# Kernel optimization log

Measured on AMD Instinct MI355X. Metric: run time of the kernel, lower is better.

## Reference

```python
"""One inference step of a 1-layer hybrid streaming encoder (Griffin-style parallel branches).

Layer (per layer l < DEPTH):
  xn = RMSNorm(x)
  [x_rnn | x_pool | gate_logits] = xn @ w_in        (one combined input projection)
  branch A: causal depthwise conv (width 4) -> RG-LRU (block-diagonal gates, per-token scan)
  branch B: multi-scale causal trailing-mean pooling (windows 2,4,8,16 on 4 channel groups),
            minus the token, per-group linear map, per-channel scale
  merged = sigmoid(g_A) * (A @ w_br_lru) + sigmoid(g_B) * (B @ w_br_pool)
  x = x + merged @ w_out
  x = x + ConvFFN(RMSNorm(x))    (up-projection -> causal depthwise conv width 3 -> GeGLU -> down)
final RMSNorm.

Inputs:
  x_prompt (BATCH, SEQ, D_MODEL)           first SEQ frames of new streams (positions 0..SEQ-1)
  x_sample (DEC_BATCH, DEC_SEQ, D_MODEL)   next frames of running streams (positions PAST_LEN..)
  state_lru_h    (DEPTH, DEC_BATCH, D_RNN)                 RG-LRU hidden state
  state_lru_conv (DEPTH, DEC_BATCH, LRU_CONV-1, D_RNN)     last 3 RG-LRU conv input rows
  state_pool     (DEPTH, DEC_BATCH, POOL_HIST, D_POOL)     last 15 pooling input rows
  state_ffn_conv (DEPTH, DEC_BATCH, FFN_CONV-1, 2*D_FF)    last 2 up-projected FFN rows
  followed by the weights (leading DEPTH axis per layer, norm_final shared).
Output tuple:
  (y_prompt (BATCH, SEQ, D_MODEL), y_sample (DEC_BATCH, DEC_SEQ, D_MODEL),
   new_lru_h_prompt (DEPTH, BATCH, D_RNN), new_lru_conv_prompt (DEPTH, BATCH, 3, D_RNN),
   new_pool_prompt (DEPTH, BATCH, 15, D_POOL), new_ffn_conv_prompt (DEPTH, BATCH, 2, 2*D_FF),
   new_lru_h_sample (DEPTH, DEC_BATCH, D_RNN), new_lru_conv_sample (DEPTH, DEC_BATCH, 3, D_RNN),
   new_pool_sample (DEPTH, DEC_BATCH, 15, D_POOL), new_ffn_conv_sample (DEPTH, DEC_BATCH, 2, 2*D_FF))
"""
import jax, jax.numpy as jnp
from jax import lax

D_MODEL = 1024
BATCH = 8
SEQ = 4096
DEPTH = 1
DEC_BATCH = 16
DEC_SEQ = 16
PAST_LEN = 2048

D_RNN = D_MODEL
N_LRU_BLOCKS = 16
LRU_BLOCK = D_RNN // N_LRU_BLOCKS
LRU_CONV = 4
LRU_C = 8.0
D_POOL = D_MODEL
POOL_WINDOWS = (2, 4, 8, 16)
N_POOL_GROUPS = len(POOL_WINDOWS)
POOL_GROUP = D_POOL // N_POOL_GROUPS
POOL_HIST = max(POOL_WINDOWS) - 1
N_BRANCH = 2
D_IN = D_RNN + D_POOL + N_BRANCH * D_MODEL
D_FF = 3 * D_MODEL
FFN_CONV = 3
EPS = 1e-6


def rmsnorm(x, g):
    xf = x.astype(jnp.float32)
    y = xf * lax.rsqrt(jnp.mean(xf * xf, axis=-1, keepdims=True) + EPS)
    return (y * g.astype(jnp.float32)).astype(x.dtype)


def causal_dwconv(x, prev, w, b):
    width = w.shape[0]
    t_len = x.shape[1]
    buf = jnp.concatenate([prev.astype(x.dtype), x], axis=1)
    y = buf[:, 0:t_len] * w[0]
    for k in range(1, width):
        y = y + buf[:, k:k + t_len] * w[k]
    return y + b, buf[:, -(width - 1):]


def rg_lru(u, h0, w_a, b_a, w_x, b_x, lam):
    bsz, t_len, _ = u.shape
    ub = u.reshape(bsz, t_len, N_LRU_BLOCKS, LRU_BLOCK)
    r = jax.nn.sigmoid(jnp.einsum('btnc,ncd->btnd', ub, w_a).reshape(bsz, t_len, D_RNN) + b_a)
    i = jax.nn.sigmoid(jnp.einsum('btnc,ncd->btnd', ub, w_x).reshape(bsz, t_len, D_RNN) + b_x)
    log_a = (-LRU_C * r.astype(jnp.float32)) * jax.nn.softplus(-lam.astype(jnp.float32))
    a = jnp.exp(log_a)
    mult = jnp.sqrt(-jnp.expm1(2.0 * log_a))
    b = mult * (i * u).astype(jnp.float32)
    b = b.at[:, 0].add(a[:, 0] * h0.astype(jnp.float32))

    def combine(left, right):
        a1, b1 = left
        a2, b2 = right
        return a1 * a2, a2 * b1 + b2

    _, h = lax.associative_scan(combine, (a, b), axis=1)
    return h.astype(u.dtype), h[:, -1]


def multiscale_pool(p, prev, offset, w_pool, scale):
    bsz, t_len, _ = p.shape
    buf = jnp.concatenate([prev.astype(p.dtype), p], axis=1)
    buf_f = buf.astype(jnp.float32)
    cs = jnp.concatenate([jnp.zeros((bsz, 1, D_POOL), jnp.float32), jnp.cumsum(buf_f, axis=1)], axis=1)
    end = cs[:, POOL_HIST + 1:]
    pos = offset + jnp.arange(t_len)
    outs = []
    for g, w in enumerate(POOL_WINDOWS):
        sl = slice(g * POOL_GROUP, (g + 1) * POOL_GROUP)
        start = POOL_HIST + 1 - w
        s = end[..., sl] - cs[:, start:start + t_len, sl]
        cnt = jnp.minimum(pos + 1, w).astype(jnp.float32)[None, :, None]
        outs.append(s / cnt)
    pooled = (jnp.concatenate(outs, axis=-1) - p.astype(jnp.float32)).astype(p.dtype)
    pooled = pooled.reshape(bsz, t_len, N_POOL_GROUPS, POOL_GROUP)
    y = jnp.einsum('btgc,gcd->btgd', pooled, w_pool).reshape(bsz, t_len, D_POOL) * scale
    return y, buf[:, -POOL_HIST:]


def conv_ffn(xn, prev, w_up, w_conv, b_conv, w_down):
    h = xn @ w_up
    h, new_buf = causal_dwconv(h, prev, w_conv, b_conv)
    g, v = h[..., :D_FF], h[..., D_FF:]
    return (jax.nn.gelu(g) * v) @ w_down, new_buf


def trunk_layer(x, h0, lru_buf, pool_buf, ffn_buf, offset,
                norm_mix, w_in, conv_lru_w, conv_lru_b, w_ra, b_ra, w_ix, b_ix, lru_lambda,
                w_pool, pool_scale, w_br_lru, w_br_pool, w_out,
                norm_ffn, w_up, conv_ffn_w, conv_ffn_b, w_down):
    bsz, t_len, _ = x.shape
    xn = rmsnorm(x, norm_mix)
    z = xn @ w_in
    x_rnn = z[..., :D_RNN]
    x_pool = z[..., D_RNN:D_RNN + D_POOL]
    gate_logits = z[..., D_RNN + D_POOL:].reshape(bsz, t_len, N_BRANCH, D_MODEL)
    u, new_lru_buf = causal_dwconv(x_rnn, lru_buf, conv_lru_w, conv_lru_b)
    h, h_last = rg_lru(u, h0, w_ra, b_ra, w_ix, b_ix, lru_lambda)
    pp, new_pool_buf = multiscale_pool(x_pool, pool_buf, offset, w_pool, pool_scale)
    gates = jax.nn.sigmoid(gate_logits)
    merged = gates[:, :, 0] * (h @ w_br_lru) + gates[:, :, 1] * (pp @ w_br_pool)
    x = x + merged @ w_out
    f, new_ffn_buf = conv_ffn(rmsnorm(x, norm_ffn), ffn_buf, w_up, conv_ffn_w, conv_ffn_b, w_down)
    x = x + f
    return x, h_last, new_lru_buf, new_pool_buf, new_ffn_buf


def run_stack(x, st_h, st_lru, st_pool, st_ffn, offset, layer_w, norm_final):
    hs, lrus, pools, ffns = [], [], [], []
    for l in range(DEPTH):
        x, h_last, lb, pb, fb = trunk_layer(x, st_h[l], st_lru[l], st_pool[l], st_ffn[l], offset,
                                           *[w[l] for w in layer_w])
        hs.append(h_last)
        lrus.append(lb)
        pools.append(pb)
        ffns.append(fb)
    return (rmsnorm(x, norm_final), jnp.stack(hs), jnp.stack(lrus), jnp.stack(pools), jnp.stack(ffns))


def setup_inputs(seed: int = 0) -> dict:
    key = jax.random.key(seed)
    ks = jax.random.split(key, 32)

    def nrm(k, shape, scale):
        return jax.random.normal(k, shape, jnp.float32) * scale

    u_lam = jax.random.uniform(ks[12], (DEPTH, D_RNN), jnp.float32, 0.9, 0.999)
    return {
        'x_prompt': nrm(ks[0], (BATCH, SEQ, D_MODEL), 1.0),
        'x_sample': nrm(ks[1], (DEC_BATCH, DEC_SEQ, D_MODEL), 1.0),
        'state_lru_h': nrm(ks[2], (DEPTH, DEC_BATCH, D_RNN), 0.5),
        'state_lru_conv': nrm(ks[3], (DEPTH, DEC_BATCH, LRU_CONV - 1, D_RNN), 1.0),
        'state_pool': nrm(ks[4], (DEPTH, DEC_BATCH, POOL_HIST, D_POOL), 1.0),
        'state_ffn_conv': nrm(ks[5], (DEPTH, DEC_BATCH, FFN_CONV - 1, 2 * D_FF), 1.0),
        'norm_mix': 1.0 + nrm(ks[6], (DEPTH, D_MODEL), 0.02),
        'w_in': nrm(ks[7], (DEPTH, D_MODEL, D_IN), D_MODEL ** -0.5),
        'conv_lru_w': nrm(ks[8], (DEPTH, LRU_CONV, D_RNN), 0.5),
        'conv_lru_b': nrm(ks[9], (DEPTH, D_RNN), 0.02),
        'w_ra': nrm(ks[10], (DEPTH, N_LRU_BLOCKS, LRU_BLOCK, LRU_BLOCK), LRU_BLOCK ** -0.5),
        'b_ra': nrm(ks[11], (DEPTH, D_RNN), 0.02),
        'w_ix': nrm(ks[13], (DEPTH, N_LRU_BLOCKS, LRU_BLOCK, LRU_BLOCK), LRU_BLOCK ** -0.5),
        'b_ix': nrm(ks[14], (DEPTH, D_RNN), 0.02),
        'lru_lambda': jnp.log(u_lam) - jnp.log1p(-u_lam),
        'w_pool': nrm(ks[15], (DEPTH, N_POOL_GROUPS, POOL_GROUP, POOL_GROUP), POOL_GROUP ** -0.5),
        'pool_scale': 1.0 + nrm(ks[16], (DEPTH, D_POOL), 0.02),
        'w_br_lru': nrm(ks[17], (DEPTH, D_RNN, D_MODEL), D_RNN ** -0.5),
        'w_br_pool': nrm(ks[18], (DEPTH, D_POOL, D_MODEL), D_POOL ** -0.5),
        'w_out': nrm(ks[19], (DEPTH, D_MODEL, D_MODEL), D_MODEL ** -0.5),
        'norm_ffn': 1.0 + nrm(ks[20], (DEPTH, D_MODEL), 0.02),
        'w_up': nrm(ks[21], (DEPTH, D_MODEL, 2 * D_FF), D_MODEL ** -0.5),
        'conv_ffn_w': nrm(ks[22], (DEPTH, FFN_CONV, 2 * D_FF), 0.5),
        'conv_ffn_b': nrm(ks[23], (DEPTH, 2 * D_FF), 0.02),
        'w_down': nrm(ks[24], (DEPTH, D_FF, D_MODEL), D_FF ** -0.5),
        'norm_final': 1.0 + nrm(ks[25], (D_MODEL,), 0.02),
    }


def reference(x_prompt, x_sample, state_lru_h, state_lru_conv, state_pool, state_ffn_conv,
              norm_mix, w_in, conv_lru_w, conv_lru_b, w_ra, b_ra, w_ix, b_ix, lru_lambda,
              w_pool, pool_scale, w_br_lru, w_br_pool, w_out,
              norm_ffn, w_up, conv_ffn_w, conv_ffn_b, w_down, norm_final):
    layer_w = (norm_mix, w_in, conv_lru_w, conv_lru_b, w_ra, b_ra, w_ix, b_ix, lru_lambda,
               w_pool, pool_scale, w_br_lru, w_br_pool, w_out,
               norm_ffn, w_up, conv_ffn_w, conv_ffn_b, w_down)
    dt = x_prompt.dtype
    p_h0 = jnp.zeros((DEPTH, BATCH, D_RNN), jnp.float32)
    p_lru0 = jnp.zeros((DEPTH, BATCH, LRU_CONV - 1, D_RNN), dt)
    p_pool0 = jnp.zeros((DEPTH, BATCH, POOL_HIST, D_POOL), dt)
    p_ffn0 = jnp.zeros((DEPTH, BATCH, FFN_CONV - 1, 2 * D_FF), dt)
    y_prompt, p_h, p_lru, p_pool, p_ffn = run_stack(x_prompt, p_h0, p_lru0, p_pool0, p_ffn0, 0,
                                                    layer_w, norm_final)
    y_sample, s_h, s_lru, s_pool, s_ffn = run_stack(x_sample, state_lru_h, state_lru_conv, state_pool,
                                                    state_ffn_conv, PAST_LEN, layer_w, norm_final)
    return (y_prompt, y_sample, p_h, p_lru, p_pool, p_ffn, s_h, s_lru, s_pool, s_ffn)
```

## Files before the change

kernel.hip:

```cpp
#include <hip/hip_runtime.h>
#include <cstdio>
#include <cstdint>
#define MK_ONE_LAUNCH 1
namespace pg8 {
#define PG8_LAS __attribute__((address_space(3)))
typedef unsigned short bf16_t;
typedef short bf16x8 __attribute__((ext_vector_type(8)));
typedef float f32x4 __attribute__((ext_vector_type(4)));
typedef unsigned u32x4 __attribute__((ext_vector_type(4)));
typedef unsigned u32x2 __attribute__((ext_vector_type(2)));
constexpr int BM = 256, BK = 64, HALF = 128, HTB = HALF * BK * 2  , STAGE_BYTES = 8 * HTB, NXCD = 8, WGM = 8;

__host__ __device__ __forceinline__ int lds_byte(int r, int c) { const int st = (r >> 4) * 2 + (c >> 5), rr = r & 15, cc = c & 31, ob = rr * 64 + cc * 2; return st * 1024 + (ob ^ (((ob >> 9) & 1) << 5)); }
__host__ __device__ __forceinline__ void stage_rc(int b, int& R, int& C) { const int st = b / 1024, sb = b % 1024, swz = sb ^ (((sb >> 9) & 1) << 5); R = (st >> 1) * 16 + swz / 64; C = (st & 1) * 32 + (swz % 64) / 2; }
__host__ __device__ __forceinline__ int perm32(int rho) { const int n = rho >> 4, i = rho & 15; return 8 * (i >> 2) + 4 * n + (i & 3); }
__host__ __device__ __forceinline__ int amap_row(int R) { return 128 * (R >> 6) + 8 * (R & 15) + ((R >> 4) & 3); }

struct Unit { int pm, pn; };
struct Gemm { const bf16_t* A; const bf16_t* Bt; int K, lda, ldb; };

struct StaticOrder {
    int nM, nN, nwg, G, c;
    __host__ __device__ void init(int M, int N, int G_, int c_) { nM = M / BM; nN = N / BM; nwg = nM * nN; G = G_; c = c_; }
    __host__ __device__ bool next(int i, Unit& u) const {
        const long L = (long)i * G + c; if (L >= nwg) return false;
        int wgid = (int)L; { const int q = nwg / NXCD, r = nwg % NXCD, xcd = wgid % NXCD, off = wgid / NXCD; wgid = (xcd < r ? xcd * (q + 1) : r * (q + 1) + (xcd - r) * q) + off; }
        const int nig = WGM * nN, gid = wgid / nig, fm = gid * WGM, gsz = (nM - fm) < WGM ? (nM - fm) : WGM;
        u.pm = fm + ((wgid % nig) % gsz); u.pn = (wgid % nig) / gsz; return true;
    }
    __device__ __forceinline__ void a_ready(const Unit&) const {}
    __device__ __forceinline__ void done(const Unit&) const {}
};
struct StripOrder {
    int pm0, pn, cnt;
    __device__ __forceinline__ bool next(int i, Unit& u) const { if (i >= cnt) return false; u.pm = pm0 + i; u.pn = pn; return true; }
    __device__ __forceinline__ void a_ready(const Unit&) const {}
    __device__ __forceinline__ void done(const Unit&) const {}
};

__device__ __forceinline__ unsigned cvt_pk_bf16(float lo, float hi) { unsigned r; asm volatile("v_cvt_pk_bf16_f32 %0, %1, %2" : "=v"(r) : "v"(lo), "v"(hi)); return r; }

template <class Epi, class Sched, bool ALIGN_EPI = false, bool SP2 = false>
__device__ __forceinline__ void gemm_phase(PG8_LAS unsigned char* lds, const Gemm g, const Sched& S, const Epi& E) {
    const int tid = threadIdx.x, wid = __builtin_amdgcn_readfirstlane(tid >> 6), lane = tid & 63, wr = wid >> 2, wc = wid & 3, fr = lane & 15, fq = lane >> 4;
    const int K = g.K, nt = K / BK;
    unsigned voffA[2], voffB[2];
#pragma unroll
    for (int i = 0; i < 2; ++i) { int R, C; stage_rc(tid * 16 + i * 8192, R, C); const int Rb = Epi::PERM ? ((R & ~31) + perm32(R & 31)) : R; const int Ra = Epi::AMAP ? amap_row(R) : R;
        voffA[i] = (unsigned)(Ra * g.lda + C) * 2u; voffB[i] = (unsigned)(Rb * g.ldb + C) * 2u; }
    const size_t kstep = (size_t)(BK * 2);
    const size_t hstepA = Epi::AMAP ? (size_t)4 * g.lda * 2 : (size_t)HALF * g.lda * 2;
    const size_t hstepB = (size_t)HALF * g.ldb * 2;
    const size_t tstepA = (size_t)BM * g.lda * 2, tstepB = (size_t)BM * g.ldb * 2;
    const unsigned ldsw = (unsigned)wid * 1024u;
    const int aoff = lds_byte(wr * 64 + fr, fq * 8), boff = lds_byte(wc * 32 + fr, fq * 8);
#define PG8_SA(b, h) (((b) * 2 + (h)) * HTB)
#define PG8_SB(b, h) ((4 + (b) * 2 + (h)) * HTB)
#define PG8_STAGE(bufoff, gbase, voff) do { _Pragma("unroll") for (int _i = 0; _i < 2; ++_i) \
        __builtin_amdgcn_global_load_lds((const unsigned*)((const char*)(gbase) + (voff)[_i]), (PG8_LAS unsigned*)(lds + (bufoff) + ldsw + _i * 8192), 16, 0, 0); } while (0)
#define PG8_LDA(dst, b, h) do { _Pragma("unroll") for (int m = 0; m < 4; ++m) _Pragma("unroll") for (int k = 0; k < 2; ++k) dst[m][k] = *(const PG8_LAS bf16x8*)(lds + PG8_SA(b, h) + aoff + m * 2048 + k * 1024); } while (0)
#define PG8_LDB(dst, b, h) do { _Pragma("unroll") for (int n = 0; n < 2; ++n) _Pragma("unroll") for (int k = 0; k < 2; ++k) dst[n][k] = *(const PG8_LAS bf16x8*)(lds + PG8_SB(b, h) + boff + n * 2048 + k * 1024); } while (0)
#define PG8_MMA(ai, bj, At, Bt) do { __builtin_amdgcn_s_setprio(1); _Pragma("unroll") for (int m = 0; m < 4; ++m) _Pragma("unroll") for (int n = 0; n < 2; ++n) _Pragma("unroll") for (int k = 0; k < 2; ++k) \
        acc[ai][bj][m][n] = __builtin_amdgcn_mfma_f32_16x16x32_bf16(Bt[n][k], At[m][k], acc[ai][bj][m][n], 0, 0, 0); __builtin_amdgcn_s_setprio(0); } while (0)
#define PG8_WAIT_V(n) asm volatile("s_waitcnt vmcnt(" #n ")" ::: "memory")
#define PG8_WAIT_L(n) asm volatile("s_waitcnt lgkmcnt(" #n ")" ::: "memory")
#define PG8_BAR __builtin_amdgcn_s_barrier()
#define PG8_SCHED __builtin_amdgcn_sched_barrier(0)
    Unit cur, nxt; int ui = 0;
    if (!S.next(0, cur)) return;
    f32x4 acc[2][2][4][2];
#pragma unroll
    for (int a = 0; a < 2; ++a)
#pragma unroll
        for (int b = 0; b < 2; ++b)
#pragma unroll
            for (int m = 0; m < 4; ++m)
#pragma unroll
                for (int n = 0; n < 2; ++n) acc[a][b][m][n] = (f32x4){0.f, 0.f, 0.f, 0.f};
    bf16x8 At[4][2], B0[2][2], B1[2][2];
    const char* cA = (const char*)g.A + (size_t)cur.pm * tstepA; const char* cB = (const char*)g.Bt + (size_t)cur.pn * tstepB;
    S.a_ready(cur);
    if constexpr (SP2) {
        PG8_STAGE(PG8_SB(0, 0), cB, voffB); PG8_STAGE(PG8_SB(0, 1), cB + hstepB, voffB); PG8_STAGE(PG8_SA(0, 0), cA, voffA); PG8_STAGE(PG8_SA(0, 1), cA + hstepA, voffA);
        if (wr == 1) PG8_BAR;
        PG8_WAIT_V(2); PG8_BAR;
        PG8_STAGE(PG8_SB(1, 0), cB + kstep, voffB); PG8_STAGE(PG8_SA(1, 0), cA + kstep, voffA); PG8_STAGE(PG8_SB(1, 1), cB + hstepB + kstep, voffB);
        PG8_WAIT_V(6); PG8_BAR;
    } else {
        PG8_STAGE(PG8_SB(0, 0), cB, voffB); PG8_STAGE(PG8_SA(0, 0), cA, voffA); PG8_STAGE(PG8_SB(0, 1), cB + hstepB, voffB); PG8_STAGE(PG8_SA(0, 1), cA + hstepA, voffA);
        if (wr == 1) PG8_BAR;
        PG8_WAIT_V(4); PG8_BAR;
        PG8_STAGE(PG8_SB(1, 0), cB + kstep, voffB); PG8_STAGE(PG8_SA(1, 0), cA + kstep, voffA); PG8_STAGE(PG8_SB(1, 1), cB + hstepB + kstep, voffB);
        PG8_WAIT_V(6); PG8_BAR;
    }
    for (;;) {
        const bool has_next = S.next(ui + 1, nxt);
        const char* nA = has_next ? (const char*)g.A + (size_t)nxt.pm * tstepA : cA; const char* nB = has_next ? (const char*)g.Bt + (size_t)nxt.pn * tstepB : cB;
        for (int t = 0; t < nt; t += 2) {
            const bool last = (t == nt - 2);
            const char* a1 = cA + (size_t)(t + 1) * kstep;
            const char* a2 = last ? nA : cA + (size_t)(t + 2) * kstep; const char* b2 = last ? nB : cB + (size_t)(t + 2) * kstep;
            const char* a3 = a2 + kstep; const char* b3 = b2 + kstep;
            if (last && has_next) S.a_ready(nxt);
            if constexpr (Epi::MID) { if (t == (nt >> 1)) E.template mid<2, 2>(acc, cur, 0, 0, wr, wc, fr, fq); }
            if constexpr (SP2) {
            PG8_LDB(B0, 0, 0); PG8_LDB(B1, 0, 1); PG8_SCHED; PG8_LDA(At, 0, 0); PG8_STAGE(PG8_SA(1, 1), a1 + hstepA, voffA);
            PG8_WAIT_V(8); PG8_WAIT_L(0); PG8_BAR; PG8_MMA(0, 0, At, B0); PG8_MMA(0, 1, At, B1); PG8_BAR; PG8_SCHED;
            PG8_LDA(At, 0, 1); PG8_STAGE(PG8_SB(0, 0), b2, voffB); PG8_STAGE(PG8_SB(0, 1), b2 + hstepB, voffB); PG8_STAGE(PG8_SA(0, 0), a2, voffA);
            PG8_WAIT_V(8); PG8_WAIT_L(0); PG8_BAR; PG8_MMA(1, 0, At, B0); PG8_MMA(1, 1, At, B1); PG8_BAR; PG8_SCHED;
            PG8_LDB(B0, 1, 0); PG8_LDB(B1, 1, 1); PG8_SCHED; PG8_LDA(At, 1, 0); PG8_STAGE(PG8_SA(0, 1), a2 + hstepA, voffA);
            PG8_WAIT_V(8); PG8_WAIT_L(0); PG8_BAR; PG8_MMA(0, 0, At, B0); PG8_MMA(0, 1, At, B1); PG8_BAR; PG8_SCHED;
            PG8_LDA(At, 1, 1); PG8_STAGE(PG8_SB(1, 0), b3, voffB); PG8_STAGE(PG8_SB(1, 1), b3 + hstepB, voffB); PG8_STAGE(PG8_SA(1, 0), a3, voffA);
            PG8_WAIT_V(8); PG8_WAIT_L(0); PG8_BAR; PG8_MMA(1, 0, At, B0); PG8_MMA(1, 1, At, B1); PG8_BAR; PG8_SCHED;
            } else {
            PG8_LDB(B0, 0, 0); PG8_SCHED; PG8_LDA(At, 0, 0); PG8_STAGE(PG8_SA(1, 1), a1 + hstepA, voffA);
            PG8_WAIT_L(8); PG8_BAR; PG8_WAIT_L(0); PG8_MMA(0, 0, At, B0); PG8_BAR; PG8_SCHED;
            PG8_LDB(B1, 0, 1); PG8_STAGE(PG8_SB(0, 0), b2, voffB);
            PG8_BAR; PG8_WAIT_L(0); PG8_MMA(0, 1, At, B1); PG8_BAR;
            PG8_LDA(At, 0, 1); PG8_STAGE(PG8_SA(0, 0), a2, voffA);
            PG8_BAR; PG8_WAIT_L(0); PG8_MMA(1, 0, At, B0); PG8_BAR; PG8_SCHED;
            PG8_STAGE(PG8_SB(0, 1), b2 + hstepB, voffB);
            PG8_WAIT_V(6); PG8_BAR; PG8_MMA(1, 1, At, B1); PG8_BAR;
            PG8_LDB(B0, 1, 0); PG8_SCHED; PG8_LDA(At, 1, 0); PG8_STAGE(PG8_SA(0, 1), a2 + hstepA, voffA);
            PG8_WAIT_L(8); PG8_BAR; PG8_WAIT_L(0); PG8_MMA(0, 0, At, B0); PG8_BAR; PG8_SCHED;
            PG8_LDB(B1, 1, 1); PG8_STAGE(PG8_SB(1, 0), b3, voffB);
            PG8_BAR; PG8_WAIT_L(0); PG8_MMA(0, 1, At, B1); PG8_BAR;
            PG8_LDA(At, 1, 1); PG8_STAGE(PG8_SA(1, 0), a3, voffA);
            PG8_BAR; PG8_WAIT_L(0); PG8_MMA(1, 0, At, B0); PG8_BAR; PG8_SCHED;
            PG8_STAGE(PG8_SB(1, 1), b3 + hstepB, voffB);
            PG8_WAIT_V(6); PG8_BAR; PG8_MMA(1, 1, At, B1); PG8_BAR;
            }
        }
        if constexpr (ALIGN_EPI) { if (wr == 0) PG8_BAR; }
        E.template run<2, 2>(acc, cur, 0, 0, wr, wc, fr, fq); S.done(cur);
        if (!has_next) break;
#pragma unroll
        for (int a = 0; a < 2; ++a)
#pragma unroll
            for (int b = 0; b < 2; ++b)
#pragma unroll
                for (int m = 0; m < 4; ++m)
#pragma unroll
                    for (int n = 0; n < 2; ++n) acc[a][b][m][n] = (f32x4){0.f, 0.f, 0.f, 0.f};
        cur = nxt; cA = nA; cB = nB; ++ui;
        if constexpr (ALIGN_EPI) { if (wr == 1) PG8_BAR; }
    }
    PG8_WAIT_V(0);
    if constexpr (!ALIGN_EPI) { if (wr == 0) PG8_BAR; }
    PG8_BAR;
#undef PG8_SA
#undef PG8_SB
#undef PG8_STAGE
#undef PG8_LDA
#undef PG8_LDB
#undef PG8_MMA
#undef PG8_WAIT_V
#undef PG8_WAIT_L
#undef PG8_BAR
#undef PG8_SCHED
}

template <int NB, class Epi>
__device__ __forceinline__ void sub_gemm(PG8_LAS unsigned char* lds, const Gemm g, int pm, int pn, int ai0, int bj0, const Epi& E) {
    int tid_ = threadIdx.x; asm volatile("" : "+v"(tid_));
    const int tid = tid_, wid = __builtin_amdgcn_readfirstlane(tid >> 6), lane = tid & 63, wr = wid >> 2, wc = wid & 3, fr = lane & 15, fq = lane >> 4;
    const int nt = g.K / BK;
    unsigned voffA[2], voffB[2];
#pragma unroll
    for (int i = 0; i < 2; ++i) { int R, C; stage_rc(tid * 16 + i * 8192, R, C); const int Rb = Epi::PERM ? ((R & ~31) + perm32(R & 31)) : R;
        voffA[i] = (unsigned)(R * g.lda + C) * 2u; voffB[i] = (unsigned)(Rb * g.ldb + C) * 2u; }
    const size_t kstep = (size_t)(BK * 2), hstepB = (size_t)HALF * g.ldb * 2;
    const unsigned ldsw = (unsigned)wid * 1024u;
    const int aoff = lds_byte(wr * 64 + fr, fq * 8), boff = lds_byte(wc * 32 + fr, fq * 8);
    const char* cA = (const char*)g.A + ((size_t)pm * BM + (size_t)ai0 * HALF) * g.lda * 2; const char* cB = (const char*)g.Bt + ((size_t)pn * BM + (size_t)bj0 * HALF) * g.ldb * 2;
#define SG_BUF(b, j) ((b) * 3 * HTB + (j) * HTB)
#define SG_STAGE(bufoff, gbase, voff) do { _Pragma("unroll") for (int _i = 0; _i < 2; ++_i) \
        __builtin_amdgcn_global_load_lds((const unsigned*)((const char*)(gbase) + (voff)[_i]), (PG8_LAS unsigned*)(lds + (bufoff) + ldsw + _i * 8192), 16, 0, 0); } while (0)
    f32x4 acc[1][NB][4][2];
#pragma unroll
    for (int b = 0; b < NB; ++b)
#pragma unroll
        for (int m = 0; m < 4; ++m)
#pragma unroll
            for (int n = 0; n < 2; ++n) acc[0][b][m][n] = (f32x4){0.f, 0.f, 0.f, 0.f};
    SG_STAGE(SG_BUF(0, 0), cA, voffA);
#pragma unroll
    for (int j = 0; j < NB; ++j) SG_STAGE(SG_BUF(0, 1 + j), cB + j * hstepB, voffB);
#pragma unroll 1
    for (int t = 0; t < nt; ++t) {
        const int cur = t & 1;
        if constexpr (Epi::MID) { if (t == (nt >> 1)) E.template mid<1, NB>(acc, Unit{pm, pn}, ai0 * HALF, bj0 * HALF, wr, wc, fr, fq); }
        if (t + 1 < nt) {
            SG_STAGE(SG_BUF(cur ^ 1, 0), cA + (size_t)(t + 1) * kstep, voffA);
#pragma unroll
            for (int j = 0; j < NB; ++j) SG_STAGE(SG_BUF(cur ^ 1, 1 + j), cB + j * hstepB + (size_t)(t + 1) * kstep, voffB);
            if constexpr (NB == 1) asm volatile("s_waitcnt vmcnt(4)" ::: "memory"); else asm volatile("s_waitcnt vmcnt(6)" ::: "memory");
        } else asm volatile("s_waitcnt vmcnt(0)" ::: "memory");
        __builtin_amdgcn_s_barrier();
        bf16x8 At[4][2], Bf[NB][2][2];
#pragma unroll
        for (int m = 0; m < 4; ++m)
#pragma unroll
            for (int k = 0; k < 2; ++k) At[m][k] = *(const PG8_LAS bf16x8*)(lds + SG_BUF(cur, 0) + aoff + m * 2048 + k * 1024);
#pragma unroll
        for (int j = 0; j < NB; ++j)
#pragma unroll
            for (int n = 0; n < 2; ++n)
#pragma unroll
                for (int k = 0; k < 2; ++k) Bf[j][n][k] = *(const PG8_LAS bf16x8*)(lds + SG_BUF(cur, 1 + j) + boff + n * 2048 + k * 1024);
        asm volatile("s_waitcnt lgkmcnt(0)" ::: "memory"); __builtin_amdgcn_sched_barrier(0);
#pragma unroll
        for (int j = 0; j < NB; ++j)
#pragma unroll
            for (int m = 0; m < 4; ++m)
#pragma unroll
                for (int n = 0; n < 2; ++n)
#pragma unroll
                    for (int k = 0; k < 2; ++k) acc[0][j][m][n] = __builtin_amdgcn_mfma_f32_16x16x32_bf16(Bf[j][n][k], At[m][k], acc[0][j][m][n], 0, 0, 0);
        __builtin_amdgcn_s_barrier();
    }
    E.template run<1, NB>(acc, Unit{pm, pn}, ai0 * HALF, bj0 * HALF, wr, wc, fr, fq);
#undef SG_BUF
#undef SG_STAGE
}
}
constexpr int NWAVES = 8;
constexpr int DM = 1024, NBATCH = 8, SEQ = 4096, SBATCH = 16, SSEQ = 16, PAST = 2048;
constexpr int MP = NBATCH * SEQ, MS = SBATCH * SSEQ, M = MP + MS, NTILE = M / 256, STILE = MP / 256;
constexpr int DIN = 4096, DFF = 3072, DUP = 6144;
constexpr float EPS = 1e-6f;
constexpr size_t OFF_Y = 0, OFF_HP = (size_t)M * DM, OFF_LCP = OFF_HP + NBATCH * DM, OFF_PLP = OFF_LCP + NBATCH * 3 * DM, OFF_FCP = OFF_PLP + NBATCH * 15 * DM,
                 OFF_HS = OFF_FCP + NBATCH * 2 * DUP, OFF_LCS = OFF_HS + SBATCH * DM, OFF_PLS = OFF_LCS + SBATCH * 3 * DM, OFF_FCS = OFF_PLS + SBATCH * 15 * DM,
                 OUT_TOTAL = OFF_FCS + SBATCH * 2 * DUP;
constexpr size_t MiB = 1u << 20;
constexpr size_t WS_CTL = 0, CTL_ZERO_BYTES = 64 * 1024;
constexpr size_t WS_WIN = 1 * MiB, WS_WCAT = 9 * MiB, WS_WOUT = 13 * MiB, WS_WUP = 15 * MiB, WS_WDN = 27 * MiB, WS_WG = 33 * MiB;
constexpr size_t WS_SSQ = 33 * MiB + 512 * 1024, WS_SSQ2 = 37 * MiB + 768 * 1024, WS_SUMM = WS_SSQ;
static_assert(WS_SSQ + (size_t)M * 128 <= WS_SSQ2 && WS_SSQ2 + (size_t)M * 128 <= 42 * MiB, "ssq map");
constexpr size_t WS_R0 = 42 * MiB, WS_R1 = 107 * MiB, WS_R2 = 236 * MiB, WS_R3 = 365 * MiB, WS_END = 494 * MiB;
static_assert((size_t)M * DM * 2 <= WS_R1 - WS_R0 && (size_t)M * 2048 * 2 <= WS_R2 - WS_R1 && (size_t)M * 2048 * 2 <= WS_R3 - WS_R2 && (size_t)M * 2048 * 2 <= WS_END - WS_R3 && (size_t)M * DFF * 2 <= WS_END - WS_R2, "ws map");
constexpr int CW_BAR = 1024;
constexpr int RING_BYTES = 131072;
constexpr int MISC_OFF = RING_BYTES, RS_OFF = RING_BYTES + 512, EDGE_START_OFF = RS_OFF + 4096, EDGE_MID_OFF = EDGE_START_OFF + 2048, EDGE_PREV_OFF = EDGE_MID_OFF + 2048;
constexpr int LDS_BYTES = 147456;
static_assert(EDGE_PREV_OFF + 2048 <= LDS_BYTES, "LDS map");

#define GAS __attribute__((address_space(1)))
#define LAS __attribute__((address_space(3)))
typedef unsigned short bf16;
typedef unsigned v4u __attribute__((ext_vector_type(4)));
typedef unsigned v2u __attribute__((ext_vector_type(2)));
typedef float f32x4 __attribute__((ext_vector_type(4)));
typedef short bf16x8 __attribute__((ext_vector_type(8)));
#define LDS_WAIT() asm volatile("s_waitcnt lgkmcnt(0)" ::: "memory")
#define VM_WAIT() asm volatile("s_waitcnt vmcnt(0)" ::: "memory")
__device__ __forceinline__ unsigned f2bf(float f) { unsigned u = __builtin_bit_cast(unsigned, f); return (u + 0x7fffu + ((u >> 16) & 1u)) >> 16; }
__device__ __forceinline__ unsigned pk2(float lo, float hi) { return f2bf(lo) | (f2bf(hi) << 16); }
__device__ __forceinline__ float bflo(unsigned w) { return __builtin_bit_cast(float, w << 16); }
__device__ __forceinline__ float bfhi(unsigned w) { return __builtin_bit_cast(float, w & 0xffff0000u); }
__device__ __forceinline__ float sigmoidf_fast(float x) { return __builtin_amdgcn_rcpf(1.0f + __builtin_amdgcn_exp2f(-1.4426950408889634f * x)); }
__device__ __forceinline__ float gelu_tanh(float g) { const float z = g * (1.0f + 0.044715f * g * g); return g * __builtin_amdgcn_rcpf(1.0f + __builtin_amdgcn_exp2f(-2.302208198f * z)); }
__device__ __forceinline__ float wave_sum(float v) {
#pragma unroll
    for (int o = 1; o < 64; o <<= 1) v += __shfl_xor(v, o);
    return v;
}

#define XB_TMO      128
#define XB_XCNT(j)  (256  + 64 * (j))
#define XB_XSUB(j)  (1280 + 64 * (j))
#define XB_XGEN(j)  (2304 + 64 * (j))
#define XB_TOP      3328
#define XB_TOPGEN   3392
#define XCD_BAR_WORDS 3456
#define XB_SPIN_CAP (1u << 20)
static_assert((CW_BAR + XCD_BAR_WORDS) * 4 <= (int)CTL_ZERO_BYTES, "barrier words inside the memset region");
__device__ __forceinline__ unsigned xb_ld(unsigned* p)              { return __hip_atomic_load(p, __ATOMIC_RELAXED, __HIP_MEMORY_SCOPE_AGENT); }
__device__ __forceinline__ unsigned xb_add(unsigned* p, unsigned v) { return __hip_atomic_fetch_add(p, v, __ATOMIC_RELAXED, __HIP_MEMORY_SCOPE_AGENT); }
__device__ __forceinline__ unsigned xb_xcc_id() { return (unsigned)__builtin_amdgcn_s_getreg((3 << 11) | 20) & 0xFu; }
#define XB_SPIN(cond, bar) do { unsigned _sp = 0; while (cond) { __builtin_amdgcn_s_sleep(1); \
    if ((++_sp & 255u) == 0u) { if (xb_ld(&(bar)[XB_TMO])) break; if (_sp > XB_SPIN_CAP) { atomicAdd(&(bar)[XB_TMO], 1u); break; } } } } while (0)
struct XcdBarrier { unsigned* bar; unsigned x; volatile LAS unsigned* st; };
__device__ __forceinline__ XcdBarrier xcd_barrier_post(unsigned* bar, volatile LAS unsigned* st) {
    XcdBarrier b; b.bar = bar; b.x = xb_xcc_id(); b.st = st;
    if (threadIdx.x == 0) (void)xb_add(&bar[XB_XCNT(b.x)], 1u);
    return b;
}
__device__ __forceinline__ void xcd_barrier_complete(unsigned* bar, unsigned x, unsigned& nloc, unsigned& nx) {
    const unsigned G = gridDim.x * gridDim.y * gridDim.z;
    unsigned sum, cnt, mine, sp = 0u;
    for (;;) {
        sum = 0u; cnt = 0u; mine = 0u;
#pragma unroll
        for (unsigned j = 0; j < 16; ++j) { const unsigned c = xb_ld(&bar[XB_XCNT(j)]); sum += c; cnt += (c > 0u) ? 1u : 0u; mine = (j == x) ? c : mine; }
        if (sum == G) break;
        __builtin_amdgcn_s_sleep(1);
        if ((++sp & 255u) == 0u) { if (xb_ld(&bar[XB_TMO])) break; if (sp > XB_SPIN_CAP) { atomicAdd(&bar[XB_TMO], 1u); break; } }
    }
    nloc = mine > 0u ? mine : 1u; nx = cnt > 0u ? cnt : 1u;
}
__device__ __forceinline__ void xcd_barrier(const XcdBarrier& b) {
    asm volatile("s_waitcnt vmcnt(0)" ::: "memory");
    __syncthreads();
    if (threadIdx.x == 0) {
        unsigned* bar = b.bar;
        __builtin_amdgcn_s_waitcnt(0);
        unsigned nloc = b.st[0], nx = b.st[1];
        if (nloc == 0u) { xcd_barrier_complete(bar, b.x, nloc, nx); b.st[0] = nloc; b.st[1] = nx; }
        const unsigned old = xb_add(&bar[XB_XSUB(b.x)], 1u);
        const unsigned gen = old / nloc;
        if (old + 1u == (gen + 1u) * nloc) {
            __builtin_amdgcn_fence(__ATOMIC_RELEASE, "agent");
            asm volatile("s_waitcnt vmcnt(0)" ::: "memory");
            const unsigned og = xb_add(&bar[XB_TOP], 1u);
            const unsigned tg = og / nx;
            if (og + 1u == (tg + 1u) * nx) xb_add(&bar[XB_TOPGEN], 1u);
            else XB_SPIN(xb_ld(&bar[XB_TOPGEN]) == tg, bar);
            __builtin_amdgcn_fence(__ATOMIC_ACQUIRE, "agent");
            xb_add(&bar[XB_XGEN(b.x)], 1u);
            asm volatile("s_waitcnt vmcnt(0)" ::: "memory");
        } else {
            XB_SPIN(xb_ld(&bar[XB_XGEN(b.x)]) == gen, bar);
            __builtin_amdgcn_fence(__ATOMIC_ACQUIRE, "agent");
            asm volatile("s_waitcnt vmcnt(0)" ::: "memory");
        }
    }
    __syncthreads();
}

struct KP {
    const float* in[26];
    float* out; unsigned char* ws;
    int ph_lo, ph_hi;
};
enum { I_XP = 0, I_XS, I_STH, I_STLC, I_STPOOL, I_STFFN, I_NMIX, I_WIN, I_CLW, I_CLB, I_WRA, I_BRA, I_WIX, I_BIX, I_LAM, I_WPOOL, I_PSCALE, I_WBRL, I_WBRP, I_WOUT, I_NFFN, I_WUP, I_CFW, I_CFB, I_WDN, I_NFIN };

using pg8::Unit;
struct EpiZ {
    static constexpr bool PERM = true, AMAP = false, MID = false;
    bf16* ZR; bf16* G;
    template <int NA, int NB> __device__ __forceinline__ void run(const f32x4 (&acc)[NA][NB][4][2], const Unit& u, int rowoff, int coloff, int wr, int wc, int fr, int fq) const {
        const int row0 = u.pm * 256 + rowoff + wr * 64 + fr; const bool gate = u.pn >= 8;
        bf16* base = gate ? G : ZR; const int col0 = (u.pn & 7) * 256 + coloff + wc * 32 + 8 * fq;
#pragma unroll
        for (int ai = 0; ai < NA; ++ai)
#pragma unroll
            for (int m = 0; m < 4; ++m) { bf16* rowp = base + (size_t)(row0 + ai * 128 + m * 16) * 2048 + col0;
#pragma unroll
                for (int bj = 0; bj < NB; ++bj) { f32x4 v0 = acc[ai][bj][m][0], v1 = acc[ai][bj][m][1];
                    if (gate) {
#pragma unroll
                        for (int j = 0; j < 4; ++j) { v0[j] = sigmoidf_fast(v0[j]); v1[j] = sigmoidf_fast(v1[j]); } }
                    v4u w; w.x = pg8::cvt_pk_bf16(v0[0], v0[1]); w.y = pg8::cvt_pk_bf16(v0[2], v0[3]); w.z = pg8::cvt_pk_bf16(v1[0], v1[1]); w.w = pg8::cvt_pk_bf16(v1[2], v1[3]);
                    *(v4u*)(rowp + bj * 128) = w; } }
    }
};
struct EpiBr {
    static constexpr bool PERM = true, AMAP = false, MID = true;
    const bf16* G; bf16* MG;
    template <int NA, int NB> __device__ __forceinline__ void mid(f32x4 (&acc)[NA][NB][4][2], const Unit& u, int rowoff, int coloff, int wr, int wc, int fr, int fq) const {
        int pm_ = u.pm, pn_ = u.pn; asm volatile("" : "+s"(pm_), "+s"(pn_));
        const int row0 = pm_ * 256 + rowoff + wr * 64 + fr, col0 = pn_ * 256 + coloff + wc * 32 + 8 * fq;
#pragma unroll
        for (int ai = 0; ai < NA; ++ai)
#pragma unroll
            for (int m = 0; m < 4; ++m) { const size_t row = (size_t)(row0 + ai * 128 + m * 16);
#pragma unroll
                for (int bj = 0; bj < NB; ++bj) { const int col = col0 + bj * 128;
                    const v4u ga = *(const v4u*)(G + row * 2048 + col), gb = *(const v4u*)(G + row * 2048 + 1024 + col);
                    const float a_[8] = {bflo(ga.x), bfhi(ga.x), bflo(ga.y), bfhi(ga.y), bflo(ga.z), bfhi(ga.z), bflo(ga.w), bfhi(ga.w)};
                    const float b_[8] = {bflo(gb.x), bfhi(gb.x), bflo(gb.y), bfhi(gb.y), bflo(gb.z), bfhi(gb.z), bflo(gb.w), bfhi(gb.w)};
#pragma unroll
                    for (int e = 0; e < 4; ++e) { acc[ai][bj][m][0][e] *= a_[e] * __builtin_amdgcn_rcpf(fmaxf(b_[e], 1e-30f)); acc[ai][bj][m][1][e] *= a_[4 + e] * __builtin_amdgcn_rcpf(fmaxf(b_[4 + e], 1e-30f)); } } }
    }
    template <int NA, int NB> __device__ __forceinline__ void run(const f32x4 (&acc)[NA][NB][4][2], const Unit& u, int rowoff, int coloff, int wr, int wc, int fr, int fq) const {
        const int row0 = u.pm * 256 + rowoff + wr * 64 + fr, col0 = u.pn * 256 + coloff + wc * 32 + 8 * fq;
#pragma unroll
        for (int ai = 0; ai < NA; ++ai)
#pragma unroll
            for (int m = 0; m < 4; ++m) { const size_t row = (size_t)(row0 + ai * 128 + m * 16);
#pragma unroll
                for (int bj = 0; bj < NB; ++bj) { const int col = col0 + bj * 128;
                    const v4u gw = *(const v4u*)(G + row * 2048 + 1024 + col);
                    const f32x4 g0 = {bflo(gw.x), bfhi(gw.x), bflo(gw.y), bfhi(gw.y)}, g1 = {bflo(gw.z), bfhi(gw.z), bflo(gw.w), bfhi(gw.w)};
                    const f32x4 v0 = acc[ai][bj][m][0] * g0, v1 = acc[ai][bj][m][1] * g1;
                    v4u w; w.x = pg8::cvt_pk_bf16(v0[0], v0[1]); w.y = pg8::cvt_pk_bf16(v0[2], v0[3]); w.z = pg8::cvt_pk_bf16(v1[0], v1[1]); w.w = pg8::cvt_pk_bf16(v1[2], v1[3]);
                    *(v4u*)(MG + row * 1024 + col) = w; } }
    }
};
template <bool DOWN> struct EpiRes {
    static constexpr bool PERM = true, AMAP = false, MID = false;
    const float* xp; const float* xs; float* Y; bf16* XG2; const float* g2; float* SSQ;
    template <int NA, int NB> __device__ __forceinline__ void run(const f32x4 (&acc)[NA][NB][4][2], const Unit& u, int rowoff, int coloff, int wr, int wc, int fr, int fq) const {
        const int row0 = u.pm * 256 + rowoff + wr * 64 + fr, col0 = u.pn * 256 + coloff + wc * 32 + 8 * fq;
        const float* xb = DOWN ? (const float*)Y : (u.pm < STILE ? xp : xs - (size_t)MP * DM);
        f32x4 gg[NB][2];
        if (!DOWN) {
#pragma unroll
            for (int bj = 0; bj < NB; ++bj) { gg[bj][0] = *(const f32x4*)(g2 + col0 + bj * 128); gg[bj][1] = *(const f32x4*)(g2 + col0 + bj * 128 + 4); } }
#pragma unroll
        for (int ai = 0; ai < NA; ++ai)
#pragma unroll
            for (int m = 0; m < 4; ++m) { const size_t row = (size_t)(row0 + ai * 128 + m * 16);
#pragma unroll
                for (int bj = 0; bj < NB; ++bj) { const size_t off = row * 1024 + col0 + bj * 128;
                    f32x4 v0 = acc[ai][bj][m][0] + *(const f32x4*)(xb + off), v1 = acc[ai][bj][m][1] + *(const f32x4*)(xb + off + 4);
                    *(f32x4*)(Y + off) = v0; *(f32x4*)(Y + off + 4) = v1;
                    float s = (v0[0] * v0[0] + v0[1] * v0[1]) + (v0[2] * v0[2] + v0[3] * v0[3]) + (v1[0] * v1[0] + v1[1] * v1[1]) + (v1[2] * v1[2] + v1[3] * v1[3]);
                    if (!DOWN) { v0 *= gg[bj][0]; v1 *= gg[bj][1];
                        v4u w; w.x = pg8::cvt_pk_bf16(v0[0], v0[1]); w.y = pg8::cvt_pk_bf16(v0[2], v0[3]); w.z = pg8::cvt_pk_bf16(v1[0], v1[1]); w.w = pg8::cvt_pk_bf16(v1[2], v1[3]);
                        *(v4u*)(XG2 + off) = w; }
                    s += __shfl_xor(s, 16); s += __shfl_xor(s, 32);
                    if (fq == 0) SSQ[row * 32 + u.pn * 8 + ((coloff >> 7) + bj) * 4 + wc] = s; } }
    }
};
__device__ __forceinline__ float row_rs(const float* SSQ, size_t row) {
    const f32x4* q = (const f32x4*)(SSQ + row * 32); float s = 0.f;
#pragma unroll
    for (int k = 0; k < 8; ++k) { const f32x4 a = q[k]; s += (a[0] + a[1]) + (a[2] + a[3]); }
    return 1.0f / sqrtf(s * (1.f / DM) + EPS);
}
struct EpiUpS {
    static constexpr bool PERM = true, AMAP = false, MID = false;
    bf16* ACT; const float* cw; const float* cb; const float* stf; float* ofs; const float* SSQ;
    template <int NA, int NB> __device__ __forceinline__ void run(const f32x4 (&acc)[NA][NB][4][2], const Unit& u, int rowoff, int coloff, int wr, int wc, int fr, int fq) const {
        static_assert(NA == 1 && NB == 2, "sample FFN epilogue works on half sub-units");
        int pn_ = u.pn, ro_ = rowoff, fr_ = fr, fq_ = fq, wr_ = wr, wc_ = wc; asm volatile("" : "+s"(pn_), "+s"(ro_), "+v"(fr_), "+v"(fq_), "+s"(wr_), "+s"(wc_));
        const int cbase = 32 * wc_ + 8 * fq_, gcol = 128 * pn_ + cbase;
#pragma unroll
        for (int m = 0; m < 4; ++m) {
            asm volatile("" ::: "memory");
            const int lrow = ro_ + wr_ * 64 + m * 16 + fr_, seq = lrow >> 4; const size_t row = (size_t)MP + lrow;
            const float rs = row_rs(SSQ, row);
            unsigned pk[4];
#pragma unroll
            for (int n = 0; n < 2; ++n) { f32x4 gc;
#pragma unroll
                for (int bj = 0; bj < 2; ++bj) { const int oc = bj * DFF + gcol + 4 * n;
                    const f32x4 w0 = *(const f32x4*)(cw + oc), w1 = *(const f32x4*)(cw + DUP + oc), w2 = *(const f32x4*)(cw + 2 * DUP + oc), bb = *(const f32x4*)(cb + oc);
                    const f32x4 h = acc[0][bj][m][n] * rs; f32x4 hm1, hm2;
#pragma unroll
                    for (int e = 0; e < 4; ++e) { hm1[e] = __shfl_up(h[e], 1, 16); hm2[e] = __shfl_up(h[e], 2, 16); }
                    if (fr_ < 2) { const f32x4 s1 = *(const f32x4*)(stf + (size_t)(seq * 2 + 1) * DUP + oc); if (fr_ == 0) { hm1 = s1; hm2 = *(const f32x4*)(stf + (size_t)(seq * 2 + 0) * DUP + oc); } else hm2 = s1; }
                    if (fr_ >= 14) *(f32x4*)(ofs + (size_t)(seq * 2 + (fr_ - 14)) * DUP + oc) = h;
                    const f32x4 c = bb + w0 * hm2 + w1 * hm1 + w2 * h;
                    if (bj == 0) gc = c;
                    else { f32x4 a;
#pragma unroll
                        for (int e = 0; e < 4; ++e) a[e] = gelu_tanh(gc[e]) * c[e];
                        pk[2 * n] = pg8::cvt_pk_bf16(a[0], a[1]); pk[2 * n + 1] = pg8::cvt_pk_bf16(a[2], a[3]); } } }
            v4u w; w.x = pk[0]; w.y = pk[1]; w.z = pk[2]; w.w = pk[3];
            *(v4u*)(ACT + row * DFF + gcol) = w;
        }
    }
};
struct EpiUp {
    static constexpr bool PERM = true, AMAP = true, MID = false;
    bf16* ACT; const float* cw; const float* cb; const float* stf; float* ofp; float* ofs; LAS unsigned char* lx; int pm0;
    template <int NA, int NB> __device__ __forceinline__ void run(const f32x4 (&acc)[NA][NB][4][2], const Unit& u, int, int, int wr, int wc, int fr, int fq) const {
        int pm_ = u.pm, pn_ = u.pn, fr_ = fr, fq_ = fq; asm volatile("" : "+s"(pm_), "+s"(pn_), "+v"(fr_), "+v"(fq_));
        const bool samp = (pm_ == STILE); const int j = pm_ - pm0;
        const LAS float* RS = (const LAS float*)(lx + RS_OFF) + j * 256 + 128 * wr + 8 * fr_;
        const f32x4 rsa = *(const LAS f32x4*)RS, rsb = *(const LAS f32x4*)(RS + 4);
        const float rs[8] = {rsa[0], rsa[1], rsa[2], rsa[3], rsb[0], rsb[1], rsb[2], rsb[3]};
        const int cbase = 32 * wc + 8 * fq_, gcol = 128 * pn_ + cbase;
        const LAS float* Ein = (const LAS float*)(lx + (wr == 0 ? (j == 0 ? EDGE_START_OFF : EDGE_PREV_OFF) : EDGE_MID_OFF));
        LAS float* Eout = (LAS float*)(lx + (wr == 0 ? EDGE_MID_OFF : EDGE_PREV_OFF));
        const int seq = samp ? (8 * wr + (fr_ >> 1)) : (pm_ >> 4);
        const bool lastp = (!samp) && ((pm_ & 15) == 15) && wr == 1 && fr_ == 15;
        bf16* ap = ACT + (size_t)(pm_ * 256 + 128 * wr + 8 * fr_) * DFF + gcol;
#pragma unroll
        for (int n = 0; n < 2; ++n) {
            f32x4 gc[8];
#pragma unroll
            for (int bj = 0; bj < 2; ++bj) {
                const int cc = bj * 128 + cbase + 4 * n, oc = bj * DFF + gcol + 4 * n;
                const f32x4 w0 = *(const f32x4*)(cw + oc), w1 = *(const f32x4*)(cw + DUP + oc), w2 = *(const f32x4*)(cw + 2 * DUP + oc), bb = *(const f32x4*)(cb + oc);
                const f32x4 h6 = acc[1][bj][2][n] * rs[6], h7 = acc[1][bj][3][n] * rs[7];
                f32x4 hm1, hm2;
#pragma unroll
                for (int e = 0; e < 4; ++e) { hm1[e] = __shfl_up(h7[e], 1, 16); hm2[e] = __shfl_up(h6[e], 1, 16); }
                if (!samp) {
                    if (fr_ == 0) { hm2 = *(const LAS f32x4*)(Ein + cc); hm1 = *(const LAS f32x4*)(Ein + 256 + cc); }
                    if (fr_ == 15) { *(LAS f32x4*)(Eout + cc) = h6; *(LAS f32x4*)(Eout + 256 + cc) = h7; }
                    if (lastp) { *(f32x4*)(ofp + (size_t)(seq * 2 + 0) * DUP + oc) = h6; *(f32x4*)(ofp + (size_t)(seq * 2 + 1) * DUP + oc) = h7; }
                } else {
                    if (!(fr_ & 1)) { hm2 = *(const f32x4*)(stf + (size_t)(seq * 2 + 0) * DUP + oc); hm1 = *(const f32x4*)(stf + (size_t)(seq * 2 + 1) * DUP + oc); }
                    else { *(f32x4*)(ofs + (size_t)(seq * 2 + 0) * DUP + oc) = h6; *(f32x4*)(ofs + (size_t)(seq * 2 + 1) * DUP + oc) = h7; }
                }
                f32x4 p2 = hm2, p1 = hm1;
#pragma unroll
                for (int q = 0; q < 8; ++q) {
                    const f32x4 hq = (q == 6) ? h6 : (q == 7) ? h7 : acc[q >> 2][bj][q & 3][n] * rs[q];
                    const f32x4 c = bb + w0 * p2 + w1 * p1 + w2 * hq;
                    p2 = p1; p1 = hq;
                    if (bj == 0) gc[q] = c;
                    else { f32x4 a;
#pragma unroll
                        for (int e = 0; e < 4; ++e) a[e] = gelu_tanh(gc[q][e]) * c[e];
                        v2u w; w.x = pg8::cvt_pk_bf16(a[0], a[1]); w.y = pg8::cvt_pk_bf16(a[2], a[3]);
                        *(v2u*)(ap + (size_t)q * DFF + 4 * n) = w; }
                }
            }
        }
        LDS_WAIT();
    }
};
template <class RowMap>
__device__ __forceinline__ void p0_transpose_item(const float* W, int ldw, int k0, int n0, bf16* WT, size_t ldt, int kcol0, RowMap drow, const float* kscale, LAS float* scr, int lane) {
#pragma unroll 8
    for (int i = 0; i < 32; ++i) { const int kk = 2 * i + (lane >> 5); float v = W[(size_t)(k0 + kk) * ldw + n0 + (lane & 31)]; if (kscale) v *= kscale[k0 + kk]; scr[kk * 33 + (lane & 31)] = v; }
    LDS_WAIT(); asm volatile("" ::: "memory");
    const int c = lane & 7;
#pragma unroll
    for (int j = 0; j < 4; ++j) { const int n = (lane >> 3) + 8 * j; const LAS float* s = scr + (8 * c) * 33 + n;
        v4u o; o.x = pk2(s[0 * 33], s[1 * 33]); o.y = pk2(s[2 * 33], s[3 * 33]); o.z = pk2(s[4 * 33], s[5 * 33]); o.w = pk2(s[6 * 33], s[7 * 33]);
        *(v4u*)(WT + (size_t)drow(n0 + n) * ldt + kcol0 + k0 + 8 * c) = o; }
    LDS_WAIT(); asm volatile("" ::: "memory");
}
struct RowId { __device__ __forceinline__ int operator()(int n) const { return n; } };
struct RowUp { __device__ __forceinline__ int operator()(int n) const { const int half = n >= DFF ? 1 : 0, c = n - half * DFF; return (c >> 7) * 256 + half * 128 + (c & 127); } };

__device__ __forceinline__ void p0_prologue(const KP& p, LAS unsigned char* lds, int vcu, int G, int wave, int lane) {
    LAS float* scr = (LAS float*)(lds + wave * 16384);
    const int gw = vcu * NWAVES + wave, NGW = G * NWAVES;
    unsigned char* ws = p.ws;
    bf16* Win_t = (bf16*)(ws + WS_WIN); bf16* Wcat_t = (bf16*)(ws + WS_WCAT); bf16* Wout_t = (bf16*)(ws + WS_WOUT); bf16* Wup_t = (bf16*)(ws + WS_WUP); bf16* Wdn_t = (bf16*)(ws + WS_WDN); bf16* Wg_t = (bf16*)(ws + WS_WG);
    constexpr int I_IN = (DM / 64) * (DIN / 32), I_UP = (DM / 64) * (DUP / 32), I_SQ = (DM / 64) * (DM / 32), I_DN = (DFF / 64) * (DM / 32), I_G = 32 * 2;
    constexpr int NITEMS = I_IN + I_UP + 2 * I_SQ + I_DN + I_G;
    for (int it = gw; it < NITEMS; it += NGW) {
        int r = it;
        if (r < I_IN) { const int nblk = DIN / 32; p0_transpose_item(p.in[I_WIN], DIN, 64 * (r / nblk), 32 * (r % nblk), Win_t, DM, 0, RowId(), nullptr, scr, lane); continue; } r -= I_IN;
        if (r < I_UP) { const int nblk = DUP / 32; p0_transpose_item(p.in[I_WUP], DUP, 64 * (r / nblk), 32 * (r % nblk), Wup_t, DM, 0, RowUp(), nullptr, scr, lane); continue; } r -= I_UP;
        if (r < I_SQ) { const int nblk = DM / 32; p0_transpose_item(p.in[I_WBRL], DM, 64 * (r / nblk), 32 * (r % nblk), Wcat_t, 2048, 0, RowId(), nullptr, scr, lane); continue; } r -= I_SQ;
        if (r < I_SQ) { const int nblk = DM / 32; p0_transpose_item(p.in[I_WOUT], DM, 64 * (r / nblk), 32 * (r % nblk), Wout_t, DM, 0, RowId(), nullptr, scr, lane); continue; } r -= I_SQ;
        if (r < I_DN) { const int nblk = DM / 32; p0_transpose_item(p.in[I_WDN], DM, 64 * (r / nblk), 32 * (r % nblk), Wdn_t, DFF, 0, RowId(), nullptr, scr, lane); continue; } r -= I_DN;
        { const int mat = r >> 1, nb = r & 1; const float* W = (mat < 16 ? p.in[I_WRA] : p.in[I_WIX]) + (size_t)(mat & 15) * 4096;
          p0_transpose_item(W, 64, 0, 32 * nb, Wg_t + (size_t)mat * 4096, 64, 0, RowId(), nullptr, scr, lane); }
    }
    {
        const float* wpool = p.in[I_WPOOL]; const float* psc = p.in[I_PSCALE]; const float* wbp = p.in[I_WBRP];
        for (int it = gw; it < 4 * 32 * 16; it += NGW) {
            const int g = it >> 9, kc = (it >> 4) & 31, nc = it & 15; const int nn = nc * 64 + lane;
            float a[8];
#pragma unroll
            for (int i = 0; i < 8; ++i) a[i] = 0.f;
            const float* wp = wpool + (size_t)(g * 256 + kc * 8) * 256;
            for (int j = 0; j < 256; j += 4) {
                float b[4];
#pragma unroll
                for (int jj = 0; jj < 4; ++jj) b[jj] = wbp[(size_t)(256 * g + j + jj) * DM + nn] * psc[256 * g + j + jj];
#pragma unroll
                for (int i = 0; i < 8; ++i) { const f32x4 w = *(const f32x4*)(wp + i * 256 + j); a[i] += w[0] * b[0] + w[1] * b[1] + w[2] * b[2] + w[3] * b[3]; }
            }
            v4u o; o.x = pk2(a[0], a[1]); o.y = pk2(a[2], a[3]); o.z = pk2(a[4], a[5]); o.w = pk2(a[6], a[7]);
            *(v4u*)(Wcat_t + (size_t)nn * 2048 + 1024 + 256 * g + kc * 8) = o;
        }
    }
    {
        bf16* XN = (bf16*)(ws + WS_R0); const float* g1 = p.in[I_NMIX];
        f32x4 gv[4];
#pragma unroll
        for (int j = 0; j < 4; ++j) gv[j] = *((const f32x4*)g1 + lane + 64 * j);
        for (int m = gw; m < M; m += NGW) {
            const float* xrow = m < MP ? p.in[I_XP] + (size_t)m * DM : p.in[I_XS] + (size_t)(m - MP) * DM;
            const f32x4* xr = (const f32x4*)xrow + lane; f32x4 v[4]; float s = 0.f;
#pragma unroll
            for (int j = 0; j < 4; ++j) { v[j] = xr[64 * j]; s += (v[j][0] * v[j][0] + v[j][1] * v[j][1]) + (v[j][2] * v[j][2] + v[j][3] * v[j][3]); }
            const float rstd = 1.0f / sqrtf(wave_sum(s) * (1.f / DM) + EPS);
            v2u* o8 = (v2u*)(XN + (size_t)m * DM) + lane;
#pragma unroll
            for (int j = 0; j < 4; ++j) { const f32x4 y = v[j] * rstd * gv[j]; v2u o; o.x = pk2(y[0], y[1]); o.y = pk2(y[2], y[3]); o8[64 * j] = o; }
        }
    }
}

constexpr int XR_OFF = 0, XR_BYTES = 16 * 19 * 128, SEG_OFF = 40960, CIN_OFF = 45056;
template <bool FINAL>
__device__ __forceinline__ void lru_unit(const KP& p, LAS unsigned char* lds, int pm, int n, int tid, int lane, int wave) {
    constexpr bool samp = true;
    const bf16* ZR = (const bf16*)(p.ws + WS_R1); const bf16* Wg_t = (const bf16*)(p.ws + WS_WG);
    typedef float f32x2v __attribute__((ext_vector_type(2)));
    f32x2v* SUMM = (f32x2v*)(p.ws + WS_SUMM);
    bf16* HP = (bf16*)(p.ws + WS_R3);
    LAS unsigned char* XR = lds + XR_OFF; LAS f32x2v* SEG = (LAS f32x2v*)(lds + SEG_OFF); LAS float* CIN = (LAS float*)(lds + CIN_OFF);
    const int t0 = samp ? 0 : 256 * (pm & 15);
    __syncthreads();
    for (int idx = tid; idx < 304 * 8; idx += NWAVES * 64) {
        const int row = idx >> 3, ck = idx & 7, g = row / 19, k = row - g * 19, tt = 16 * g + k - 3;
        v4u v = {0u, 0u, 0u, 0u};
        if (!samp) { if (t0 + tt >= 0) v = *(const v4u*)(ZR + (size_t)(pm * 256 + tt) * 2048 + n * 64 + ck * 8); }
        else if (k < 3) { const float* s = p.in[I_STLC] + (size_t)(g * 3 + k) * DM + n * 64 + ck * 8; const f32x4 a = *(const f32x4*)s, b = *(const f32x4*)(s + 4);
            v.x = pk2(a[0], a[1]); v.y = pk2(a[2], a[3]); v.z = pk2(b[0], b[1]); v.w = pk2(b[2], b[3]); }
        else v = *(const v4u*)(ZR + (size_t)(MP + 16 * g + k - 3) * 2048 + n * 64 + ck * 8);
        *(LAS v4u*)(XR + row * 128 + ck * 16) = v;
    }
    if (FINAL && !samp && tid < 64) {
        const int npre = pm & 15; f32x2v sv[15];
#pragma unroll
        for (int k = 0; k < 15; ++k) sv[k] = (k < npre) ? SUMM[(size_t)(pm - npre + k) * DM + n * 64 + tid] : (f32x2v){1.f, 0.f};
        float c = 0.f;
#pragma unroll
        for (int k = 0; k < 15; ++k) c = sv[k].y + sv[k].x * c;
        CIN[tid] = c;
    }
    __syncthreads();
    const int i16 = lane & 15, fq = lane >> 4;
    const float* cwl = p.in[I_CLW]; const float* cbl = p.in[I_CLB];
    bf16x8 fa[2][2];
#pragma unroll
    for (int ks = 0; ks < 2; ++ks) {
        const int ch0 = 32 * ks + 8 * fq; f32x4 w[4][2], bb[2];
#pragma unroll
        for (int tp = 0; tp < 4; ++tp) { w[tp][0] = *(const f32x4*)(cwl + tp * DM + n * 64 + ch0); w[tp][1] = *(const f32x4*)(cwl + tp * DM + n * 64 + ch0 + 4); }
        bb[0] = *(const f32x4*)(cbl + n * 64 + ch0); bb[1] = *(const f32x4*)(cbl + n * 64 + ch0 + 4);
#pragma unroll
        for (int m = 0; m < 2; ++m) {
            const int tau = 8 * (i16 >> 2) + 4 * m + (i16 & 3), T = 32 * wave + tau, rb = (T >> 4) * 19 + (T & 15);
            f32x4 u0 = bb[0], u1 = bb[1];
#pragma unroll
            for (int tp = 0; tp < 4; ++tp) { const v4u x = *(const LAS v4u*)(XR + (rb + tp) * 128 + ch0 * 2);
                u0 += w[tp][0] * (f32x4){bflo(x.x), bfhi(x.x), bflo(x.y), bfhi(x.y)}; u1 += w[tp][1] * (f32x4){bflo(x.z), bfhi(x.z), bflo(x.w), bfhi(x.w)}; }
            v4u f; f.x = pk2(u0[0], u0[1]); f.y = pk2(u0[2], u0[3]); f.z = pk2(u1[0], u1[1]); f.w = pk2(u1[2], u1[3]);
            fa[m][ks] = __builtin_bit_cast(bf16x8, f);
        }
    }
    float hloc[4][8], pc[4][8], P8[4], H8[4];
    const int T0 = 32 * wave + 8 * fq, rb0 = (T0 >> 4) * 19 + (T0 & 15);
#pragma unroll
    for (int nb = 0; nb < 4; ++nb) {
        const int ch = 16 * nb + i16, gch = n * 64 + ch;
        f32x4 aR[2] = {{0.f, 0.f, 0.f, 0.f}, {0.f, 0.f, 0.f, 0.f}}, aI[2] = {{0.f, 0.f, 0.f, 0.f}, {0.f, 0.f, 0.f, 0.f}};
#pragma unroll
        for (int ks = 0; ks < 2; ++ks) {
            const bf16x8 bR = *(const bf16x8*)(Wg_t + (size_t)(n * 64 + ch) * 64 + 8 * fq + 32 * ks);
            const bf16x8 bI = *(const bf16x8*)(Wg_t + (size_t)((16 + n) * 64 + ch) * 64 + 8 * fq + 32 * ks);
#pragma unroll
            for (int m = 0; m < 2; ++m) { aR[m] = __builtin_amdgcn_mfma_f32_16x16x32_bf16(fa[m][ks], bR, aR[m], 0, 0, 0); aI[m] = __builtin_amdgcn_mfma_f32_16x16x32_bf16(fa[m][ks], bI, aI[m], 0, 0, 0); }
        }
        float x[11];
#pragma unroll
        for (int r = 0; r < 11; ++r) x[r] = __builtin_bit_cast(float, (unsigned)(*(const LAS unsigned short*)(XR + (rb0 + r) * 128 + ch * 2)) << 16);
        const float c0 = cwl[gch], c1 = cwl[DM + gch], c2 = cwl[2 * DM + gch], c3 = cwl[3 * DM + gch], cbv = cbl[gch];
        const float bra = p.in[I_BRA][gch], bix = p.in[I_BIX][gch], lam = p.in[I_LAM][gch];
        const float zz = -lam, sp = fmaxf(zz, 0.f) + log1pf(expf(-fabsf(zz))), c8 = -8.0f * sp;
        float hl = 0.f, P = 1.f;
#pragma unroll
        for (int q = 0; q < 8; ++q) {
            const float u = cbv + c0 * x[q] + c1 * x[q + 1] + c2 * x[q + 2] + c3 * x[q + 3];
            const float r = sigmoidf_fast(aR[q >> 2][q & 3] + bra), ig = sigmoidf_fast(aI[q >> 2][q & 3] + bix);
            const float la = r * c8, a = __builtin_amdgcn_exp2f(la * 1.4426950408889634f);
            const float x2 = 2.0f * la, em_small = -x2 * (1.0f + x2 * (0.5f + x2 * (0.16666667f + x2 * 0.041666668f))), em = (x2 > -0.05f) ? em_small : (1.0f - a * a);
            const float b = sqrtf(em) * ig * u;
            hl = a * hl + b; P = P * a;
            hloc[nb][q] = hl; pc[nb][q] = P;
        }
        P8[nb] = P; H8[nb] = hl;
    }
    float Pf[4][4], Hf[4][4];
#pragma unroll
    for (int nb = 0; nb < 4; ++nb)
#pragma unroll
        for (int f = 0; f < 4; ++f) { Pf[nb][f] = __shfl(P8[nb], i16 + 16 * f); Hf[nb][f] = __shfl(H8[nb], i16 + 16 * f); }
    if (!samp) {
        if (fq == 0) {
#pragma unroll
            for (int nb = 0; nb < 4; ++nb) { float hw = 0.f, pw = 1.f;
#pragma unroll
                for (int f = 0; f < 4; ++f) { hw = Hf[nb][f] + Pf[nb][f] * hw; pw *= Pf[nb][f]; }
                SEG[wave * 64 + 16 * nb + i16] = (f32x2v){pw, hw}; }
        }
        __syncthreads();
        if (!FINAL) {
            if (tid < 64) { float hu = 0.f, pu = 1.f;
#pragma unroll
                for (int w = 0; w < 8; ++w) { const f32x2v s = SEG[w * 64 + tid]; hu = s.y + s.x * hu; pu *= s.x; }
                SUMM[(size_t)pm * DM + n * 64 + tid] = (f32x2v){pu, hu}; }
            return;
        }
    }
#pragma unroll
    for (int nb = 0; nb < 4; ++nb) {
        const int ch = 16 * nb + i16, gch = n * 64 + ch;
        float c;
        if (!samp) {
            c = CIN[ch];
#pragma unroll
            for (int w = 0; w < 8; ++w) { const f32x2v s = SEG[w * 64 + ch]; if (w < wave) c = s.y + s.x * c; }
#pragma unroll
            for (int f = 0; f < 4; ++f) if (f < fq) c = Hf[nb][f] + Pf[nb][f] * c;
        } else {
            const int sq = 2 * wave + (fq >> 1);
            c = p.in[I_STH][(size_t)sq * DM + gch];
            if (fq & 1) { const float pp = (fq == 1) ? Pf[nb][0] : Pf[nb][2], hh = (fq == 1) ? Hf[nb][0] : Hf[nb][2]; c = hh + pp * c; }
        }
        bf16* hp = HP + (size_t)(pm * 256 + T0) * 2048 + gch; float hlast = 0.f;
#pragma unroll
        for (int q = 0; q < 8; ++q) { const float h = hloc[nb][q] + pc[nb][q] * c; hp[(size_t)q * 2048] = (bf16)f2bf(h); hlast = h; }
        if (!samp) { if ((pm & 15) == 15 && wave == 7 && fq == 3) p.out[OFF_HP + (size_t)(pm >> 4) * DM + gch] = hlast; }
        else if (fq & 1) p.out[OFF_HS + (size_t)(2 * wave + (fq >> 1)) * DM + gch] = hlast;
    }
}

constexpr int XL_BYTES = 33280, XL_SEG = 2 * XL_BYTES, XL_CW = XL_SEG + 4096;
__device__ __forceinline__ void lru_task(const KP& p, LAS unsigned char* lds, int s, int n, int hf, int tid, int lane, int wave) {
    const bf16* ZR = (const bf16*)(p.ws + WS_R1); const bf16* Wg_t = (const bf16*)(p.ws + WS_WG); bf16* HP = (bf16*)(p.ws + WS_R3);
    typedef float f32x2v __attribute__((ext_vector_type(2)));
    LAS f32x2v* SEG = (LAS f32x2v*)(lds + XL_SEG); LAS float* CW = (LAS float*)(lds + XL_CW);
    const int i16 = lane & 15, fq = lane >> 4;
    const float* cwl = p.in[I_CLW]; const float* cbl = p.in[I_CLB];
    const size_t rowbase = (size_t)s * SEQ;
    __syncthreads();
    if (tid < 320) { const int tp = tid >> 6, c = tid & 63; CW[tid] = tp < 4 ? cwl[tp * DM + n * 64 + c] : cbl[n * 64 + c]; }
    for (int idx = tid; idx < 259 * 8; idx += NWAVES * 64) { const int row = idx >> 3, ck = idx & 7; v4u v = {0u, 0u, 0u, 0u};
        if (row >= 3) v = *(const v4u*)(ZR + (rowbase + row - 3) * 2048 + n * 64 + ck * 8);
        *(LAS v4u*)(lds + row * 128 + ck * 16) = v; }
    bf16x8 bR[2][2], bI[2][2]; float c0[2], c1[2], c2[2], c3[2], cbv[2], bra[2], bix[2], c8[2], cin[2];
#pragma unroll
    for (int b2 = 0; b2 < 2; ++b2) { const int ch = 16 * (2 * hf + b2) + i16, gch = n * 64 + ch;
#pragma unroll
        for (int ks = 0; ks < 2; ++ks) { bR[b2][ks] = *(const bf16x8*)(Wg_t + (size_t)(n * 64 + ch) * 64 + 8 * fq + 32 * ks); bI[b2][ks] = *(const bf16x8*)(Wg_t + (size_t)((16 + n) * 64 + ch) * 64 + 8 * fq + 32 * ks); }
        c0[b2] = cwl[gch]; c1[b2] = cwl[DM + gch]; c2[b2] = cwl[2 * DM + gch]; c3[b2] = cwl[3 * DM + gch]; cbv[b2] = cbl[gch];
        bra[b2] = p.in[I_BRA][gch]; bix[b2] = p.in[I_BIX][gch];
        const float zz = -p.in[I_LAM][gch]; c8[b2] = -8.0f * (fmaxf(zz, 0.f) + log1pf(expf(-fabsf(zz)))) * 1.4426950408889634f;
        cin[b2] = 0.f; }
    __syncthreads();
    for (int tt = 0; tt < 16; ++tt) {
        LAS unsigned char* XR = lds + (tt & 1) * XL_BYTES; LAS unsigned char* XN_ = lds + ((tt + 1) & 1) * XL_BYTES;
        v4u pf[5];
        if (tt < 15) {
#pragma unroll
            for (int k = 0; k < 5; ++k) { const int idx = tid + k * (NWAVES * 64); if (idx < 259 * 8) pf[k] = *(const v4u*)(ZR + (rowbase + 256 * (tt + 1) - 3 + (idx >> 3)) * 2048 + n * 64 + (idx & 7) * 8); } }
        bf16x8 fa[2][2];
#pragma unroll
        for (int ks = 0; ks < 2; ++ks) { const int ch0 = 32 * ks + 8 * fq; f32x4 w[4][2], bb[2];
#pragma unroll
            for (int tp = 0; tp < 4; ++tp) { w[tp][0] = *(const LAS f32x4*)(CW + tp * 64 + ch0); w[tp][1] = *(const LAS f32x4*)(CW + tp * 64 + ch0 + 4); }
            bb[0] = *(const LAS f32x4*)(CW + 256 + ch0); bb[1] = *(const LAS f32x4*)(CW + 256 + ch0 + 4);
#pragma unroll
            for (int m = 0; m < 2; ++m) { const int rb = 32 * wave + 8 * (i16 >> 2) + 4 * m + (i16 & 3); f32x4 u0 = bb[0], u1 = bb[1];
#pragma unroll
                for (int tp = 0; tp < 4; ++tp) { const v4u x = *(const LAS v4u*)(XR + (rb + tp) * 128 + ch0 * 2);
                    u0 += w[tp][0] * (f32x4){bflo(x.x), bfhi(x.x), bflo(x.y), bfhi(x.y)}; u1 += w[tp][1] * (f32x4){bflo(x.z), bfhi(x.z), bflo(x.w), bfhi(x.w)}; }
                v4u f; f.x = pg8::cvt_pk_bf16(u0[0], u0[1]); f.y = pg8::cvt_pk_bf16(u0[2], u0[3]); f.z = pg8::cvt_pk_bf16(u1[0], u1[1]); f.w = pg8::cvt_pk_bf16(u1[2], u1[3]);
                fa[m][ks] = __builtin_bit_cast(bf16x8, f); } }
        float hloc[2][8], pc[2][8], P8[2], H8[2];
        const int rb0 = 32 * wave + 8 * fq;
#pragma unroll
        for (int b2 = 0; b2 < 2; ++b2) { const int ch = 16 * (2 * hf + b2) + i16;
            f32x4 aR[2] = {{0.f, 0.f, 0.f, 0.f}, {0.f, 0.f, 0.f, 0.f}}, aI[2] = {{0.f, 0.f, 0.f, 0.f}, {0.f, 0.f, 0.f, 0.f}};
#pragma unroll
            for (int ks = 0; ks < 2; ++ks)
#pragma unroll
                for (int m = 0; m < 2; ++m) { aR[m] = __builtin_amdgcn_mfma_f32_16x16x32_bf16(fa[m][ks], bR[b2][ks], aR[m], 0, 0, 0); aI[m] = __builtin_amdgcn_mfma_f32_16x16x32_bf16(fa[m][ks], bI[b2][ks], aI[m], 0, 0, 0); }
            float x[11];
#pragma unroll
            for (int r = 0; r < 11; ++r) x[r] = __builtin_bit_cast(float, (unsigned)(*(const LAS unsigned short*)(XR + (rb0 + r) * 128 + ch * 2)) << 16);
            float hl = 0.f, P = 1.f;
#pragma unroll
            for (int q = 0; q < 8; ++q) {
                const float u = cbv[b2] + c0[b2] * x[q] + c1[b2] * x[q + 1] + c2[b2] * x[q + 2] + c3[b2] * x[q + 3];
                const float r = sigmoidf_fast(aR[q >> 2][q & 3] + bra[b2]), ig = sigmoidf_fast(aI[q >> 2][q & 3] + bix[b2]);
                const float a = __builtin_amdgcn_exp2f(r * c8[b2]);
                const float b = __builtin_amdgcn_sqrtf(fmaxf(__builtin_fmaf(-a, a, 1.0f), 0.f)) * ig * u;
                hl = __builtin_fmaf(a, hl, b); P = P * a; hloc[b2][q] = hl; pc[b2][q] = P; }
            P8[b2] = P; H8[b2] = hl; }
        float Pf[2][4], Hf[2][4];
#pragma unroll
        for (int b2 = 0; b2 < 2; ++b2)
#pragma unroll
            for (int f = 0; f < 4; ++f) { Pf[b2][f] = __shfl(P8[b2], i16 + 16 * f); Hf[b2][f] = __shfl(H8[b2], i16 + 16 * f); }
        if (fq == 0) {
#pragma unroll
            for (int b2 = 0; b2 < 2; ++b2) { float hw = 0.f, pw = 1.f;
#pragma unroll
                for (int f = 0; f < 4; ++f) { hw = __builtin_fmaf(Pf[b2][f], hw, Hf[b2][f]); pw *= Pf[b2][f]; }
                SEG[(tt & 1) * 256 + wave * 32 + 16 * b2 + i16] = (f32x2v){pw, hw}; } }
        if (tt < 15) {
#pragma unroll
            for (int k = 0; k < 5; ++k) { const int idx = tid + k * (NWAVES * 64); if (idx < 259 * 8) *(LAS v4u*)(XN_ + (idx >> 3) * 128 + (idx & 7) * 16) = pf[k]; } }
        LDS_WAIT(); __syncthreads();
#pragma unroll
        for (int b2 = 0; b2 < 2; ++b2) { const int ch = 16 * (2 * hf + b2) + i16, gch = n * 64 + ch;
            float c = cin[b2], call = cin[b2];
#pragma unroll
            for (int w = 0; w < 8; ++w) { const f32x2v sg = SEG[(tt & 1) * 256 + w * 32 + 16 * b2 + i16]; call = __builtin_fmaf(sg.x, call, sg.y); if (w < wave) c = __builtin_fmaf(sg.x, c, sg.y); }
            cin[b2] = call;
#pragma unroll
            for (int f = 0; f < 4; ++f) if (f < fq) c = __builtin_fmaf(Pf[b2][f], c, Hf[b2][f]);
            bf16* hp = HP + (rowbase + 256 * tt + rb0) * 2048 + gch; float hlast = 0.f;
#pragma unroll
            for (int q = 0; q < 8; ++q) { const float h = __builtin_fmaf(pc[b2][q], c, hloc[b2][q]); hp[(size_t)q * 2048] = (bf16)f2bf(h); hlast = h; }
            if (tt == 15 && wave == 7 && fq == 3) p.out[OFF_HP + (size_t)s * DM + gch] = hlast; }
    }
}

__device__ __forceinline__ void pool_load8(const KP& p, const bf16* ZR, int pm, int tt, int run, int ch, float (&v)[8]) {
    const bool samp = (pm == STILE);
    if (!samp) {
        if (256 * (pm & 15) + tt < 0) {
#pragma unroll
            for (int e = 0; e < 8; ++e) v[e] = 0.f;
            return; }
        const v4u w = *(const v4u*)(ZR + (size_t)(pm * 256 + tt) * 2048 + 1024 + ch);
        v[0] = bflo(w.x); v[1] = bfhi(w.x); v[2] = bflo(w.y); v[3] = bfhi(w.y); v[4] = bflo(w.z); v[5] = bfhi(w.z); v[6] = bflo(w.w); v[7] = bfhi(w.w);
    } else {
        const int tl = tt - 16 * run;
        if (tl < 0) { const float* s = p.in[I_STPOOL] + (size_t)(run * 15 + 15 + tl) * DM + ch; const f32x4 a = *(const f32x4*)s, b = *(const f32x4*)(s + 4);
            v[0] = a[0]; v[1] = a[1]; v[2] = a[2]; v[3] = a[3]; v[4] = b[0]; v[5] = b[1]; v[6] = b[2]; v[7] = b[3]; }
        else { const v4u w = *(const v4u*)(ZR + (size_t)(MP + tt) * 2048 + 1024 + ch);
            v[0] = bflo(w.x); v[1] = bfhi(w.x); v[2] = bflo(w.y); v[3] = bfhi(w.y); v[4] = bflo(w.z); v[5] = bfhi(w.z); v[6] = bflo(w.w); v[7] = bfhi(w.w); }
    }
}
__device__ __forceinline__ void pool_unit(const KP& p, int pm, int g, int tid) {
    const bf16* ZR = (const bf16*)(p.ws + WS_R1); bf16* HP = (bf16*)(p.ws + WS_R3);
    const bool samp = (pm == STILE);
    const int oct = tid & 31, run = tid >> 5, ch = 256 * g + 8 * oct, w = 2 << g, tf = 16 * run;
    const int pos0 = samp ? PAST : 256 * (pm & 15) + tf;
    float s[8];
#pragma unroll
    for (int e = 0; e < 8; ++e) s[e] = 0.f;
    for (int k = 1; k < w; ++k) { float v[8]; pool_load8(p, ZR, pm, tf - k, run, ch, v);
#pragma unroll
        for (int e = 0; e < 8; ++e) s[e] += v[e]; }
    for (int i = 0; i < 16; ++i) {
        float v[8], o[8]; pool_load8(p, ZR, pm, tf + i, run, ch, v);
        const int cnt = min(pos0 + i + 1, w); const float inv = 1.0f / (float)cnt;
#pragma unroll
        for (int e = 0; e < 8; ++e) { s[e] += v[e]; o[e] = s[e] * inv - v[e]; }
        v4u ow; ow.x = pk2(o[0], o[1]); ow.y = pk2(o[2], o[3]); ow.z = pk2(o[4], o[5]); ow.w = pk2(o[6], o[7]);
        *(v4u*)(HP + (size_t)(pm * 256 + tf + i) * 2048 + 1024 + ch) = ow;
        float vo[8]; pool_load8(p, ZR, pm, tf + i - w + 1, run, ch, vo);
#pragma unroll
        for (int e = 0; e < 8; ++e) s[e] -= vo[e];
    }
}
__device__ __forceinline__ void state_copy(const KP& p, int gtid, int gthreads) {
    const bf16* ZR = (const bf16*)(p.ws + WS_R1);
    constexpr int N1 = NBATCH * 3 * DM, N2 = NBATCH * 15 * DM, N3 = SBATCH * 3 * DM, N4 = SBATCH * 15 * DM;
    for (int i = gtid; i < N1 + N2 + N3 + N4; i += gthreads) {
        int r = i; size_t row, col; float* dst;
        if (r < N1) { const int b = r / (3 * DM), k = (r / DM) % 3, c = r % DM; row = (size_t)b * SEQ + SEQ - 3 + k; col = c; dst = p.out + OFF_LCP + r; }
        else if ((r -= N1) < N2) { const int b = r / (15 * DM), k = (r / DM) % 15, c = r % DM; row = (size_t)b * SEQ + SEQ - 15 + k; col = 1024 + c; dst = p.out + OFF_PLP + r; }
        else if ((r -= N2) < N3) { const int b = r / (3 * DM), k = (r / DM) % 3, c = r % DM; row = (size_t)MP + b * SSEQ + SSEQ - 3 + k; col = c; dst = p.out + OFF_LCS + r; }
        else { r -= N3; const int b = r / (15 * DM), k = (r / DM) % 15, c = r % DM; row = (size_t)MP + b * SSEQ + SSEQ - 15 + k; col = 1024 + c; dst = p.out + OFF_PLS + r; }
        *dst = __builtin_bit_cast(float, (unsigned)ZR[row * 2048 + col] << 16);
    }
}

__device__ __forceinline__ void strip_pre(const KP& p, LAS unsigned char* lds, int pm0, int pn, int cnt, int tid, int lane, int wave) {
    const float* SSQ = (const float*)(p.ws + WS_SSQ); const bf16* XG2 = (const bf16*)(p.ws + WS_R1); const bf16* Wup_t = (const bf16*)(p.ws + WS_WUP);
    LAS float* RS = (LAS float*)(lds + RS_OFF); LAS float* ES = (LAS float*)(lds + EDGE_START_OFF);
    __syncthreads();
    for (int i = tid; i < cnt * 256; i += NWAVES * 64) RS[i] = row_rs(SSQ, (size_t)pm0 * 256 + i);
    if (pm0 != STILE && (pm0 & 15) != 0) {
        float xa[2][16], rsh[2];
#pragma unroll
        for (int r = 0; r < 2; ++r) { const size_t row = (size_t)pm0 * 256 - 2 + r;
            const v4u w0 = *(const v4u*)(XG2 + row * DM + 16 * lane), w1 = *(const v4u*)(XG2 + row * DM + 16 * lane + 8);
            xa[r][0] = bflo(w0.x); xa[r][1] = bfhi(w0.x); xa[r][2] = bflo(w0.y); xa[r][3] = bfhi(w0.y); xa[r][4] = bflo(w0.z); xa[r][5] = bfhi(w0.z); xa[r][6] = bflo(w0.w); xa[r][7] = bfhi(w0.w);
            xa[r][8] = bflo(w1.x); xa[r][9] = bfhi(w1.x); xa[r][10] = bflo(w1.y); xa[r][11] = bfhi(w1.y); xa[r][12] = bflo(w1.z); xa[r][13] = bfhi(w1.z); xa[r][14] = bflo(w1.w); xa[r][15] = bfhi(w1.w);
            rsh[r] = row_rs(SSQ, row); }
        for (int c = 0; c < 32; ++c) { const int tc = 32 * wave + c; const bf16* wr_ = Wup_t + (size_t)(256 * pn + tc) * DM + 16 * lane;
            const v4u w0 = *(const v4u*)wr_, w1 = *(const v4u*)(wr_ + 8);
            const float wv[16] = {bflo(w0.x), bfhi(w0.x), bflo(w0.y), bfhi(w0.y), bflo(w0.z), bfhi(w0.z), bflo(w0.w), bfhi(w0.w), bflo(w1.x), bfhi(w1.x), bflo(w1.y), bfhi(w1.y), bflo(w1.z), bfhi(w1.z), bflo(w1.w), bfhi(w1.w)};
            float p0 = 0.f, p1 = 0.f;
#pragma unroll
            for (int e = 0; e < 16; ++e) { p0 += xa[0][e] * wv[e]; p1 += xa[1][e] * wv[e]; }
            p0 = wave_sum(p0); p1 = wave_sum(p1);
            if (lane == 0) { ES[tc] = p0 * rsh[0]; ES[256 + tc] = p1 * rsh[1]; } }
    } else { ES[tid] = 0.f; }
    __syncthreads();
}

__device__ __forceinline__ void final_norm(const KP& p, int gw, int NGW, int lane) {
    const float* SSQ2 = (const float*)(p.ws + WS_SSQ2); const float* gf = p.in[I_NFIN];
    f32x4 gv[4];
#pragma unroll
    for (int j = 0; j < 4; ++j) gv[j] = *((const f32x4*)gf + lane + 64 * j);
    for (int m = gw; m < M; m += NGW) {
        const float sv = (lane < 32) ? SSQ2[(size_t)m * 32 + lane] : 0.f;
        const float rstd = 1.0f / sqrtf(wave_sum(sv) * (1.f / DM) + EPS);
        f32x4* yr = (f32x4*)(p.out + OFF_Y + (size_t)m * DM) + lane;
#pragma unroll
        for (int j = 0; j < 4; ++j) { const f32x4 v = yr[64 * j]; yr[64 * j] = v * rstd * gv[j]; }
    }
}
#ifndef MK_ONE_LAUNCH
#define MK_ONE_LAUNCH 1
#endif
#ifndef PG8_SP2
#define PG8_SP2 false
#endif
constexpr int N_PHASES = 10;
__global__ void __launch_bounds__(NWAVES * 64, 2) mk_fwd(KP p) {
    extern __shared__ __attribute__((aligned(16))) unsigned char lds_raw[];
    LAS unsigned char* lds = (LAS unsigned char*)lds_raw;
    const int tid = threadIdx.x, lane = tid & 63, wave = __builtin_amdgcn_readfirstlane(tid >> 6);
    const int G = gridDim.x, bx = blockIdx.x, vcu = (G % 8 == 0) ? (bx % 8) * (G / 8) + bx / 8 : bx;
    volatile LAS unsigned* MISC = (volatile LAS unsigned*)(lds + MISC_OFF);
    if (tid < 32) MISC[tid] = 0u;
    __syncthreads();
    unsigned* ctl = (unsigned*)(p.ws + WS_CTL);
    const int lo = p.ph_lo, hi = p.ph_hi;
    XcdBarrier bar; bar.bar = ctl + CW_BAR; bar.x = 0; bar.st = MISC + 8;
    if (hi - lo > 1) bar = xcd_barrier_post(ctl + CW_BAR, MISC + 8);
#ifndef PH_MASK
#define PH_MASK 0x3ff
#endif
#define IN(k) (((PH_MASK >> (k)) & 1) && lo <= (k) && (k) < hi)
#ifndef REP_MASK
#define REP_MASK 0
#endif
#define PH(k) if (IN(k)) for (int rep_ = 0; rep_ <= ((REP_MASK >> (k)) & 1); ++rep_)
#define REPBAR() do { if (rep_) xcd_barrier(bar); } while (0)
#define SEAM(k) do { if (IN(k) && IN((k) + 1)) xcd_barrier(bar); } while (0)
    unsigned char* ws = p.ws;
    bf16* XN = (bf16*)(ws + WS_R0); bf16* MG = (bf16*)(ws + WS_R0); bf16* ZR = (bf16*)(ws + WS_R1); bf16* XG2 = (bf16*)(ws + WS_R1);
    bf16* GT = (bf16*)(ws + WS_R2); bf16* HP = (bf16*)(ws + WS_R3); bf16* ACT = (bf16*)(ws + WS_R2);
    bf16* Win_t = (bf16*)(ws + WS_WIN); bf16* Wcat_t = (bf16*)(ws + WS_WCAT); bf16* Wout_t = (bf16*)(ws + WS_WOUT); bf16* Wup_t = (bf16*)(ws + WS_WUP); bf16* Wdn_t = (bf16*)(ws + WS_WDN);
    float* SSQ = (float*)(ws + WS_SSQ); float* SSQ2 = (float*)(ws + WS_SSQ2);
    float* Y = p.out + OFF_Y;

    PH(0) { REPBAR(); p0_prologue(p, lds, vcu, G, wave, lane); }
    SEAM(0);
    PH(1) { REPBAR();
        pg8::Gemm g{XN, Win_t, DM, DM, DM}; pg8::StaticOrder S; S.init(MP, DIN, G, bx);
        EpiZ E{ZR, GT};
        pg8::gemm_phase<EpiZ, pg8::StaticOrder, false, PG8_SP2>(lds, g, S, E);
        for (int su = bx; su < 64; su += G) pg8::sub_gemm<1>(lds, g, STILE, su >> 2, (su >> 1) & 1, su & 1, E);
    }
    SEAM(1);
    PH(2) { REPBAR();
        state_copy(p, bx * NWAVES * 64 + tid, G * NWAVES * 64);
        for (int t = bx; t < NBATCH * 32; t += G) lru_task(p, lds, t >> 5, (t >> 1) & 15, t & 1, tid, lane, wave);
        for (int L = bx; L < 16 + NTILE * 4; L += G) {
            if (L < 16) lru_unit<true>(p, lds, STILE, L, tid, lane, wave);
            else { const int r = L - 16; pool_unit(p, r >> 2, r & 3, tid); }
        }
    }
    if (IN(2) && IN(4)) xcd_barrier(bar);
    PH(4) { REPBAR();
        pg8::Gemm g{HP, Wcat_t, 2048, 2048, 2048}; pg8::StaticOrder S; S.init(MP, DM, G, bx);
        EpiBr E{GT, MG};
        pg8::gemm_phase<EpiBr, pg8::StaticOrder, false, PG8_SP2>(lds, g, S, E);
        for (int su = bx; su < 16; su += G) pg8::sub_gemm<1>(lds, g, STILE, su >> 2, (su >> 1) & 1, su & 1, E);
    }
    if (IN(4) && IN(6)) xcd_barrier(bar);
    PH(6) { REPBAR();
        pg8::Gemm g{MG, Wout_t, DM, DM, DM}; pg8::StaticOrder S; S.init(MP, DM, G, bx);
        EpiRes<false> E{p.in[I_XP], p.in[I_XS], Y, XG2, p.in[I_NFFN], SSQ};
        pg8::gemm_phase<EpiRes<false>, pg8::StaticOrder, false, PG8_SP2>(lds, g, S, E);
        for (int su = bx; su < 16; su += G) pg8::sub_gemm<1>(lds, g, STILE, su >> 2, (su >> 1) & 1, su & 1, E);
    }
    SEAM(6);
    PH(7) { REPBAR();
        pg8::Gemm g{XG2, Wup_t, DM, DM, DM};
        for (int sidx = vcu; sidx < 768; sidx += G) {
            const int rg = sidx >> 8, v = sidx & 255, x = v >> 5, w = v & 31, pm0 = 4 * (4 * x + (w >> 3)), pn = 8 * rg + (w & 7);
            strip_pre(p, lds, pm0, pn, 4, tid, lane, wave);
            pg8::StripOrder S{pm0, pn, 4};
            EpiUp E{ACT, p.in[I_CFW], p.in[I_CFB], p.in[I_STFFN], p.out + OFF_FCP, p.out + OFF_FCS, lds, pm0};
            pg8::gemm_phase<EpiUp, pg8::StripOrder, false, PG8_SP2>(lds, g, S, E);
        }
        { EpiUpS ES{ACT, p.in[I_CFW], p.in[I_CFB], p.in[I_STFFN], p.out + OFF_FCS, SSQ};
          for (int su = bx; su < 48; su += G) pg8::sub_gemm<2>(lds, g, STILE, su >> 1, su & 1, 0, ES); }
    }
    SEAM(7);
    PH(8) { REPBAR();
        pg8::Gemm g{ACT, Wdn_t, DFF, DFF, DFF}; pg8::StaticOrder S; S.init(MP, DM, G, bx);
        EpiRes<true> E{nullptr, nullptr, Y, nullptr, nullptr, SSQ2};
        pg8::gemm_phase<EpiRes<true>, pg8::StaticOrder, false, PG8_SP2>(lds, g, S, E);
        for (int su = bx; su < 16; su += G) pg8::sub_gemm<1>(lds, g, STILE, su >> 2, (su >> 1) & 1, su & 1, E);
    }
    SEAM(8);
    PH(9) { REPBAR(); final_norm(p, vcu * NWAVES + wave, G * NWAVES, lane); }
#undef IN
#undef SEAM
}

extern "C" void kernel_launch(void* const* d_in, const int* in_sizes, int n_in, void* d_out, int out_size, void* d_ws, size_t ws_size, hipStream_t stream) {
    static int grid = 0;
    if (grid == 0) {
        if (n_in != 26 || in_sizes[0] != MP * DM || (size_t)out_size != OUT_TOTAL || ws_size < WS_END) {
            fprintf(stderr, "kernel_launch: unexpected shapes: n_in %d in0 %d out %d ws %zu (need %zu)\n", n_in, n_in > 0 ? in_sizes[0] : -1, out_size, ws_size, (size_t)WS_END); grid = -1; return; }
        int dev = 0, cus = 0, per_cu = 0;
        if (hipGetDevice(&dev) != hipSuccess || hipDeviceGetAttribute(&cus, hipDeviceAttributeMultiprocessorCount, dev) != hipSuccess) { fprintf(stderr, "kernel_launch: device query failed\n"); grid = -1; return; }
        if (hipFuncSetAttribute((const void*)mk_fwd, hipFuncAttributeMaxDynamicSharedMemorySize, LDS_BYTES) != hipSuccess) { fprintf(stderr, "kernel_launch: hipFuncSetAttribute failed\n"); grid = -1; return; }
        if (hipOccupancyMaxActiveBlocksPerMultiprocessor(&per_cu, (const void*)mk_fwd, NWAVES * 64, LDS_BYTES) != hipSuccess || per_cu < 1) {
            fprintf(stderr, "kernel_launch: occupancy query reports %d blocks per CU\n", per_cu); (void)hipGetLastError(); per_cu = 1; }
        grid = cus;
        fprintf(stderr, "kernel_launch: grid %d (cus %d, occupancy %d/CU)\n", grid, cus, per_cu);
    }
    if (grid < 0) return;
    if (hipMemsetAsync((char*)d_ws + WS_CTL, 0, CTL_ZERO_BYTES, stream) != hipSuccess) { fprintf(stderr, "kernel_launch: memset failed\n"); return; }
    KP a{};
    for (int i = 0; i < 26; ++i) a.in[i] = (const float*)d_in[i];
    a.out = (float*)d_out; a.ws = (unsigned char*)d_ws;
#if MK_ONE_LAUNCH
    a.ph_lo = 0; a.ph_hi = N_PHASES;
    hipLaunchKernelGGL(mk_fwd, dim3(grid), dim3(NWAVES * 64), LDS_BYTES, stream, a);
#else
    for (int k = 0; k < N_PHASES; ++k) { a.ph_lo = k; a.ph_hi = k + 1; hipLaunchKernelGGL(mk_fwd, dim3(grid), dim3(NWAVES * 64), LDS_BYTES, stream, a); }
#endif
    const hipError_t le = hipPeekAtLastError();
    if (le != hipSuccess) fprintf(stderr, "kernel_launch: launch failed: %s\n", hipGetErrorName(le));
}
```

Measured before the change: 1.565 ms.

## Defer weight prep, fuse final norm into down-proj epilogue, enable SP2/align

Splits phase-0 weight transposition so only the input-projection and gate weights are prepared up front, and the rest are transposed by spare blocks during phase 1. The pooled-branch weight fold now runs as a small bf16 GEMM in phase 2 instead of a scalar fp32 loop. When the grid is 256 blocks, the final RMSNorm is fused into the down-projection epilogue using per-row-panel atomic counters and a spin-wait, which removes one grid-wide seam and a separate pass over the output. It also switches the PG8_SP2 and alignment template flags on by default and processes two rows per wave in the first norm. The spin-wait adds deadlock and timeout risk, and the fused path only runs when all blocks are co-resident.

```diff
diff --git a/kernel.hip b/kernel.hip
--- a/kernel.hip
+++ b/kernel.hip
@@ -237,9 +237,9 @@
 constexpr size_t WS_WIN = 1 * MiB, WS_WCAT = 9 * MiB, WS_WOUT = 13 * MiB, WS_WUP = 15 * MiB, WS_WDN = 27 * MiB, WS_WG = 33 * MiB;
 constexpr size_t WS_SSQ = 33 * MiB + 512 * 1024, WS_SSQ2 = 37 * MiB + 768 * 1024, WS_SUMM = WS_SSQ;
 static_assert(WS_SSQ + (size_t)M * 128 <= WS_SSQ2 && WS_SSQ2 + (size_t)M * 128 <= 42 * MiB, "ssq map");
-constexpr size_t WS_R0 = 42 * MiB, WS_R1 = 107 * MiB, WS_R2 = 236 * MiB, WS_R3 = 365 * MiB, WS_END = 494 * MiB;
+constexpr size_t WS_R0 = 42 * MiB, WS_R1 = 107 * MiB, WS_R2 = 236 * MiB, WS_R3 = 365 * MiB, WS_WBP = 494 * MiB, WS_WPOOL = 496 * MiB, WS_END = 497 * MiB;
 static_assert((size_t)M * DM * 2 <= WS_R1 - WS_R0 && (size_t)M * 2048 * 2 <= WS_R2 - WS_R1 && (size_t)M * 2048 * 2 <= WS_R3 - WS_R2 && (size_t)M * 2048 * 2 <= WS_END - WS_R3 && (size_t)M * DFF * 2 <= WS_END - WS_R2, "ws map");
-constexpr int CW_BAR = 1024;
+constexpr int CW_BAR = 1024, CW_PANEL = 8192;
 constexpr int RING_BYTES = 131072;
 constexpr int MISC_OFF = RING_BYTES, RS_OFF = RING_BYTES + 512, EDGE_START_OFF = RS_OFF + 4096, EDGE_MID_OFF = EDGE_START_OFF + 2048, EDGE_PREV_OFF = EDGE_MID_OFF + 2048;
 constexpr int LDS_BYTES = 147456;
@@ -274,7 +274,7 @@
 #define XB_TOPGEN   3392
 #define XCD_BAR_WORDS 3456
 #define XB_SPIN_CAP (1u << 20)
-static_assert((CW_BAR + XCD_BAR_WORDS) * 4 <= (int)CTL_ZERO_BYTES, "barrier words inside the memset region");
+static_assert((CW_BAR + XCD_BAR_WORDS) <= CW_PANEL && (CW_PANEL + 32 * 132) * 4 <= (int)CTL_ZERO_BYTES, "control words inside the memset region");
 __device__ __forceinline__ unsigned xb_ld(unsigned* p)              { return __hip_atomic_load(p, __ATOMIC_RELAXED, __HIP_MEMORY_SCOPE_AGENT); }
 __device__ __forceinline__ unsigned xb_add(unsigned* p, unsigned v) { return __hip_atomic_fetch_add(p, v, __ATOMIC_RELAXED, __HIP_MEMORY_SCOPE_AGENT); }
 __device__ __forceinline__ unsigned xb_xcc_id() { return (unsigned)__builtin_amdgcn_s_getreg((3 << 11) | 20) & 0xFu; }
@@ -339,7 +339,7 @@
 struct EpiZ {
     static constexpr bool PERM = true, AMAP = false, MID = false;
     bf16* ZR; bf16* G;
-    template <int NA, int NB> __device__ __forceinline__ void run(const f32x4 (&acc)[NA][NB][4][2], const Unit& u, int rowoff, int coloff, int wr, int wc, int fr, int fq) const {
+    template <int NA, int NB> __device__ __forceinline__ void run(f32x4 (&acc)[NA][NB][4][2], const Unit& u, int rowoff, int coloff, int wr, int wc, int fr, int fq) const {
         const int row0 = u.pm * 256 + rowoff + wr * 64 + fr; const bool gate = u.pn >= 8;
         bf16* base = gate ? G : ZR; const int col0 = (u.pn & 7) * 256 + coloff + wc * 32 + 8 * fq;
 #pragma unroll
@@ -373,7 +373,7 @@
 #pragma unroll
                     for (int e = 0; e < 4; ++e) { acc[ai][bj][m][0][e] *= a_[e] * __builtin_amdgcn_rcpf(fmaxf(b_[e], 1e-30f)); acc[ai][bj][m][1][e] *= a_[4 + e] * __builtin_amdgcn_rcpf(fmaxf(b_[4 + e], 1e-30f)); } } }
     }
-    template <int NA, int NB> __device__ __forceinline__ void run(const f32x4 (&acc)[NA][NB][4][2], const Unit& u, int rowoff, int coloff, int wr, int wc, int fr, int fq) const {
+    template <int NA, int NB> __device__ __forceinline__ void run(f32x4 (&acc)[NA][NB][4][2], const Unit& u, int rowoff, int coloff, int wr, int wc, int fr, int fq) const {
         const int row0 = u.pm * 256 + rowoff + wr * 64 + fr, col0 = u.pn * 256 + coloff + wc * 32 + 8 * fq;
 #pragma unroll
         for (int ai = 0; ai < NA; ++ai)
@@ -391,7 +391,7 @@
 template <bool DOWN> struct EpiRes {
     static constexpr bool PERM = true, AMAP = false, MID = false;
     const float* xp; const float* xs; float* Y; bf16* XG2; const float* g2; float* SSQ;
-    template <int NA, int NB> __device__ __forceinline__ void run(const f32x4 (&acc)[NA][NB][4][2], const Unit& u, int rowoff, int coloff, int wr, int wc, int fr, int fq) const {
+    template <int NA, int NB> __device__ __forceinline__ void run(f32x4 (&acc)[NA][NB][4][2], const Unit& u, int rowoff, int coloff, int wr, int wc, int fr, int fq) const {
         const int row0 = u.pm * 256 + rowoff + wr * 64 + fr, col0 = u.pn * 256 + coloff + wc * 32 + 8 * fq;
         const float* xb = DOWN ? (const float*)Y : (u.pm < STILE ? xp : xs - (size_t)MP * DM);
         f32x4 gg[NB][2];
@@ -420,10 +420,65 @@
     for (int k = 0; k < 8; ++k) { const f32x4 a = q[k]; s += (a[0] + a[1]) + (a[2] + a[3]); }
     return 1.0f / sqrtf(s * (1.f / DM) + EPS);
 }
+struct EpiFinal {
+    static constexpr bool PERM = true, AMAP = false, MID = false;
+    float* Y; const float* gf; float* XS; unsigned* cnt; unsigned* tmo;
+    template <int NA, int NB> __device__ __forceinline__ void run(f32x4 (&acc)[NA][NB][4][2], const Unit& u, int rowoff, int coloff, int wr, int wc, int fr, int fq) const {
+        const int row0 = u.pm * 256 + rowoff + wr * 64 + fr, col0 = u.pn * 256 + coloff + wc * 32 + 8 * fq;
+#pragma unroll
+        for (int ai = 0; ai < NA; ++ai)
+#pragma unroll
+            for (int m = 0; m < 4; ++m) { const size_t row = (size_t)(row0 + ai * 128 + m * 16);
+#pragma unroll
+                for (int bj = 0; bj < NB; ++bj) { const size_t off = row * 1024 + col0 + bj * 128;
+                    acc[ai][bj][m][0] += *(const f32x4*)(Y + off); acc[ai][bj][m][1] += *(const f32x4*)(Y + off + 4);
+                    const f32x4 v0 = acc[ai][bj][m][0], v1 = acc[ai][bj][m][1];
+                    float s = (v0[0] * v0[0] + v0[1] * v0[1]) + (v0[2] * v0[2] + v0[3] * v0[3]) + (v1[0] * v1[0] + v1[1] * v1[1]) + (v1[2] * v1[2] + v1[3] * v1[3]);
+                    s += __shfl_xor(s, 16); s += __shfl_xor(s, 32);
+                    if (fq == 0) __hip_atomic_store(XS + row * 32 + u.pn * 8 + ((coloff >> 7) + bj) * 4 + wc, s, __ATOMIC_RELAXED, __HIP_MEMORY_SCOPE_AGENT); } }
+        asm volatile("s_waitcnt vmcnt(0)" ::: "memory");
+        unsigned* c = cnt + 32 * ((NA == 2) ? u.pm : (STILE + (rowoff >> 7)));
+        const unsigned want = (NA == 2) ? 32u : 64u;
+        if ((threadIdx.x & 63) == 0) __hip_atomic_fetch_add(c, 1u, __ATOMIC_RELAXED, __HIP_MEMORY_SCOPE_AGENT);
+        { unsigned sp = 0;
+          while ((unsigned)__builtin_amdgcn_readfirstlane(__hip_atomic_load(c, __ATOMIC_RELAXED, __HIP_MEMORY_SCOPE_AGENT)) < want) {
+              __builtin_amdgcn_s_sleep(2);
+              if ((++sp & 255u) == 0u) { if (__builtin_amdgcn_readfirstlane(__hip_atomic_load(tmo, __ATOMIC_RELAXED, __HIP_MEMORY_SCOPE_AGENT)) != 0u) break; if (sp > (1u << 20)) { if ((threadIdx.x & 63) == 0) atomicAdd(tmo, 1u); break; } } } }
+        f32x4 gg[NB][2];
+#pragma unroll
+        for (int bj = 0; bj < NB; ++bj) { gg[bj][0] = *(const f32x4*)(gf + col0 + bj * 128); gg[bj][1] = *(const f32x4*)(gf + col0 + bj * 128 + 4); }
+#pragma unroll
+        for (int ai = 0; ai < NA; ++ai)
+#pragma unroll
+            for (int m = 0; m < 4; ++m) { const size_t row = (size_t)(row0 + ai * 128 + m * 16); float t = 0.f;
+#pragma unroll
+                for (int k = 0; k < 8; ++k) t += __hip_atomic_load(XS + row * 32 + fq * 8 + k, __ATOMIC_RELAXED, __HIP_MEMORY_SCOPE_AGENT);
+                t += __shfl_xor(t, 16); t += __shfl_xor(t, 32);
+                const float rs = 1.0f / sqrtf(t * (1.f / DM) + EPS);
+#pragma unroll
+                for (int bj = 0; bj < NB; ++bj) { const size_t off = row * 1024 + col0 + bj * 128;
+                    *(f32x4*)(Y + off) = acc[ai][bj][m][0] * rs * gg[bj][0]; *(f32x4*)(Y + off + 4) = acc[ai][bj][m][1] * rs * gg[bj][1]; } }
+    }
+};
+struct EpiW {
+    static constexpr bool PERM = true, AMAP = false, MID = false;
+    bf16* O;
+    template <int NA, int NB> __device__ __forceinline__ void run(f32x4 (&acc)[NA][NB][4][2], const Unit& u, int rowoff, int coloff, int wr, int wc, int fr, int fq) const {
+        const int row0 = u.pm * 256 + rowoff + wr * 64 + fr, col0 = u.pn * 256 + coloff + wc * 32 + 8 * fq;
+#pragma unroll
+        for (int ai = 0; ai < NA; ++ai)
+#pragma unroll
+            for (int m = 0; m < 4; ++m)
+#pragma unroll
+                for (int bj = 0; bj < NB; ++bj) { const f32x4 v0 = acc[ai][bj][m][0], v1 = acc[ai][bj][m][1];
+                    v4u w; w.x = pg8::cvt_pk_bf16(v0[0], v0[1]); w.y = pg8::cvt_pk_bf16(v0[2], v0[3]); w.z = pg8::cvt_pk_bf16(v1[0], v1[1]); w.w = pg8::cvt_pk_bf16(v1[2], v1[3]);
+                    *(v4u*)(O + (size_t)(row0 + ai * 128 + m * 16) * 2048 + col0 + bj * 128) = w; }
+    }
+};
 struct EpiUpS {
     static constexpr bool PERM = true, AMAP = false, MID = false;
     bf16* ACT; const float* cw; const float* cb; const float* stf; float* ofs; const float* SSQ;
-    template <int NA, int NB> __device__ __forceinline__ void run(const f32x4 (&acc)[NA][NB][4][2], const Unit& u, int rowoff, int coloff, int wr, int wc, int fr, int fq) const {
+    template <int NA, int NB> __device__ __forceinline__ void run(f32x4 (&acc)[NA][NB][4][2], const Unit& u, int rowoff, int coloff, int wr, int wc, int fr, int fq) const {
         static_assert(NA == 1 && NB == 2, "sample FFN epilogue works on half sub-units");
         int pn_ = u.pn, ro_ = rowoff, fr_ = fr, fq_ = fq, wr_ = wr, wc_ = wc; asm volatile("" : "+s"(pn_), "+s"(ro_), "+v"(fr_), "+v"(fq_), "+s"(wr_), "+s"(wc_));
         const int cbase = 32 * wc_ + 8 * fq_, gcol = 128 * pn_ + cbase;
@@ -457,7 +512,7 @@
 struct EpiUp {
     static constexpr bool PERM = true, AMAP = true, MID = false;
     bf16* ACT; const float* cw; const float* cb; const float* stf; float* ofp; float* ofs; LAS unsigned char* lx; int pm0;
-    template <int NA, int NB> __device__ __forceinline__ void run(const f32x4 (&acc)[NA][NB][4][2], const Unit& u, int, int, int wr, int wc, int fr, int fq) const {
+    template <int NA, int NB> __device__ __forceinline__ void run(f32x4 (&acc)[NA][NB][4][2], const Unit& u, int, int, int wr, int wc, int fr, int fq) const {
         int pm_ = u.pm, pn_ = u.pn, fr_ = fr, fq_ = fq; asm volatile("" : "+s"(pm_), "+s"(pn_), "+v"(fr_), "+v"(fq_));
         const bool samp = (pm_ == STILE); const int j = pm_ - pm0;
         const LAS float* RS = (const LAS float*)(lx + RS_OFF) + j * 256 + 128 * wr + 8 * fr_;
@@ -525,53 +580,53 @@
     LAS float* scr = (LAS float*)(lds + wave * 16384);
     const int gw = vcu * NWAVES + wave, NGW = G * NWAVES;
     unsigned char* ws = p.ws;
-    bf16* Win_t = (bf16*)(ws + WS_WIN); bf16* Wcat_t = (bf16*)(ws + WS_WCAT); bf16* Wout_t = (bf16*)(ws + WS_WOUT); bf16* Wup_t = (bf16*)(ws + WS_WUP); bf16* Wdn_t = (bf16*)(ws + WS_WDN); bf16* Wg_t = (bf16*)(ws + WS_WG);
-    constexpr int I_IN = (DM / 64) * (DIN / 32), I_UP = (DM / 64) * (DUP / 32), I_SQ = (DM / 64) * (DM / 32), I_DN = (DFF / 64) * (DM / 32), I_G = 32 * 2;
-    constexpr int NITEMS = I_IN + I_UP + 2 * I_SQ + I_DN + I_G;
+    bf16* Win_t = (bf16*)(ws + WS_WIN); bf16* Wg_t = (bf16*)(ws + WS_WG); bf16* Wbp_t = (bf16*)(ws + WS_WBP); bf16* Wpool_b = (bf16*)(ws + WS_WPOOL);
+    constexpr int I_IN = (DM / 64) * (DIN / 32), I_SQ = (DM / 64) * (DM / 32), I_G = 32 * 2, I_PC = 4 * 256 * 256 / 512;
+    constexpr int NITEMS = I_IN + I_SQ + I_G + I_PC;
     for (int it = gw; it < NITEMS; it += NGW) {
         int r = it;
         if (r < I_IN) { const int nblk = DIN / 32; p0_transpose_item(p.in[I_WIN], DIN, 64 * (r / nblk), 32 * (r % nblk), Win_t, DM, 0, RowId(), nullptr, scr, lane); continue; } r -= I_IN;
-        if (r < I_UP) { const int nblk = DUP / 32; p0_transpose_item(p.in[I_WUP], DUP, 64 * (r / nblk), 32 * (r % nblk), Wup_t, DM, 0, RowUp(), nullptr, scr, lane); continue; } r -= I_UP;
-        if (r < I_SQ) { const int nblk = DM / 32; p0_transpose_item(p.in[I_WBRL], DM, 64 * (r / nblk), 32 * (r % nblk), Wcat_t, 2048, 0, RowId(), nullptr, scr, lane); continue; } r -= I_SQ;
-        if (r < I_SQ) { const int nblk = DM / 32; p0_transpose_item(p.in[I_WOUT], DM, 64 * (r / nblk), 32 * (r % nblk), Wout_t, DM, 0, RowId(), nullptr, scr, lane); continue; } r -= I_SQ;
-        if (r < I_DN) { const int nblk = DM / 32; p0_transpose_item(p.in[I_WDN], DM, 64 * (r / nblk), 32 * (r % nblk), Wdn_t, DFF, 0, RowId(), nullptr, scr, lane); continue; } r -= I_DN;
-        { const int mat = r >> 1, nb = r & 1; const float* W = (mat < 16 ? p.in[I_WRA] : p.in[I_WIX]) + (size_t)(mat & 15) * 4096;
-          p0_transpose_item(W, 64, 0, 32 * nb, Wg_t + (size_t)mat * 4096, 64, 0, RowId(), nullptr, scr, lane); }
-    }
-    {
-        const float* wpool = p.in[I_WPOOL]; const float* psc = p.in[I_PSCALE]; const float* wbp = p.in[I_WBRP];
-        for (int it = gw; it < 4 * 32 * 16; it += NGW) {
-            const int g = it >> 9, kc = (it >> 4) & 31, nc = it & 15; const int nn = nc * 64 + lane;
-            float a[8];
-#pragma unroll
-            for (int i = 0; i < 8; ++i) a[i] = 0.f;
-            const float* wp = wpool + (size_t)(g * 256 + kc * 8) * 256;
-            for (int j = 0; j < 256; j += 4) {
-                float b[4];
-#pragma unroll
-                for (int jj = 0; jj < 4; ++jj) b[jj] = wbp[(size_t)(256 * g + j + jj) * DM + nn] * psc[256 * g + j + jj];
-#pragma unroll
-                for (int i = 0; i < 8; ++i) { const f32x4 w = *(const f32x4*)(wp + i * 256 + j); a[i] += w[0] * b[0] + w[1] * b[1] + w[2] * b[2] + w[3] * b[3]; }
-            }
-            v4u o; o.x = pk2(a[0], a[1]); o.y = pk2(a[2], a[3]); o.z = pk2(a[4], a[5]); o.w = pk2(a[6], a[7]);
-            *(v4u*)(Wcat_t + (size_t)nn * 2048 + 1024 + 256 * g + kc * 8) = o;
-        }
+        if (r < I_SQ) { const int nblk = DM / 32; p0_transpose_item(p.in[I_WBRP], DM, 64 * (r / nblk), 32 * (r % nblk), Wbp_t, DM, 0, RowId(), p.in[I_PSCALE], scr, lane); continue; } r -= I_SQ;
+        if (r < I_G) { const int mat = r >> 1, nb = r & 1; const float* W = (mat < 16 ? p.in[I_WRA] : p.in[I_WIX]) + (size_t)(mat & 15) * 4096;
+          p0_transpose_item(W, 64, 0, 32 * nb, Wg_t + (size_t)mat * 4096, 64, 0, RowId(), nullptr, scr, lane); continue; } r -= I_G;
+        { const float* s = p.in[I_WPOOL] + (size_t)r * 512 + lane * 8; const f32x4 a = *(const f32x4*)s, b = *(const f32x4*)(s + 4);
+          v4u o; o.x = pk2(a[0], a[1]); o.y = pk2(a[2], a[3]); o.z = pk2(b[0], b[1]); o.w = pk2(b[2], b[3]); *(v4u*)(Wpool_b + (size_t)r * 512 + lane * 8) = o; }
     }
     {
         bf16* XN = (bf16*)(ws + WS_R0); const float* g1 = p.in[I_NMIX];
         f32x4 gv[4];
 #pragma unroll
         for (int j = 0; j < 4; ++j) gv[j] = *((const f32x4*)g1 + lane + 64 * j);
-        for (int m = gw; m < M; m += NGW) {
-            const float* xrow = m < MP ? p.in[I_XP] + (size_t)m * DM : p.in[I_XS] + (size_t)(m - MP) * DM;
-            const f32x4* xr = (const f32x4*)xrow + lane; f32x4 v[4]; float s = 0.f;
-#pragma unroll
-            for (int j = 0; j < 4; ++j) { v[j] = xr[64 * j]; s += (v[j][0] * v[j][0] + v[j][1] * v[j][1]) + (v[j][2] * v[j][2] + v[j][3] * v[j][3]); }
-            const float rstd = 1.0f / sqrtf(wave_sum(s) * (1.f / DM) + EPS);
-            v2u* o8 = (v2u*)(XN + (size_t)m * DM) + lane;
-#pragma unroll
-            for (int j = 0; j < 4; ++j) { const f32x4 y = v[j] * rstd * gv[j]; v2u o; o.x = pk2(y[0], y[1]); o.y = pk2(y[2], y[3]); o8[64 * j] = o; }
-        }
+        for (int m0 = gw; m0 < M; m0 += 2 * NGW) {
+            f32x4 v[2][4]; float s[2];
+#pragma unroll
+            for (int r = 0; r < 2; ++r) { const int m = m0 + r * NGW; s[r] = 0.f;
+                if (m < M) { const float* xrow = m < MP ? p.in[I_XP] + (size_t)m * DM : p.in[I_XS] + (size_t)(m - MP) * DM; const f32x4* xr = (const f32x4*)xrow + lane;
+#pragma unroll
+                    for (int j = 0; j < 4; ++j) v[r][j] = xr[64 * j]; } }
+#pragma unroll
+            for (int r = 0; r < 2; ++r) { const int m = m0 + r * NGW;
+                if (m < M) {
+#pragma unroll
+                    for (int j = 0; j < 4; ++j) s[r] += (v[r][j][0] * v[r][j][0] + v[r][j][1] * v[r][j][1]) + (v[r][j][2] * v[r][j][2] + v[r][j][3] * v[r][j][3]);
+                    const float rstd = 1.0f / sqrtf(wave_sum(s[r]) * (1.f / DM) + EPS);
+                    v2u* o8 = (v2u*)(XN + (size_t)m * DM) + lane;
+#pragma unroll
+                    for (int j = 0; j < 4; ++j) { const f32x4 y = v[r][j] * rstd * gv[j]; v2u o; o.x = pk2(y[0], y[1]); o.y = pk2(y[2], y[3]); o8[64 * j] = o; } } }
+        }
+    }
+}
+__device__ __forceinline__ void p1_weights(const KP& p, LAS unsigned char* lds, int gw, int NGW, int wave, int lane) {
+    LAS float* scr = (LAS float*)(lds + wave * 16384);
+    unsigned char* ws = p.ws;
+    bf16* Wcat_t = (bf16*)(ws + WS_WCAT); bf16* Wout_t = (bf16*)(ws + WS_WOUT); bf16* Wup_t = (bf16*)(ws + WS_WUP); bf16* Wdn_t = (bf16*)(ws + WS_WDN);
+    constexpr int I_UP = (DM / 64) * (DUP / 32), I_SQ = (DM / 64) * (DM / 32), I_DN = (DFF / 64) * (DM / 32);
+    for (int it = gw; it < I_UP + 2 * I_SQ + I_DN; it += NGW) {
+        int r = it;
+        if (r < I_SQ) { const int nblk = DM / 32; p0_transpose_item(p.in[I_WBRL], DM, 64 * (r / nblk), 32 * (r % nblk), Wcat_t, 2048, 0, RowId(), nullptr, scr, lane); continue; } r -= I_SQ;
+        if (r < I_SQ) { const int nblk = DM / 32; p0_transpose_item(p.in[I_WOUT], DM, 64 * (r / nblk), 32 * (r % nblk), Wout_t, DM, 0, RowId(), nullptr, scr, lane); continue; } r -= I_SQ;
+        if (r < I_UP) { const int nblk = DUP / 32; p0_transpose_item(p.in[I_WUP], DUP, 64 * (r / nblk), 32 * (r % nblk), Wup_t, DM, 0, RowUp(), nullptr, scr, lane); continue; } r -= I_UP;
+        { const int nblk = DM / 32; p0_transpose_item(p.in[I_WDN], DM, 64 * (r / nblk), 32 * (r % nblk), Wdn_t, DFF, 0, RowId(), nullptr, scr, lane); }
     }
 }
 
@@ -890,7 +945,10 @@
 #define MK_ONE_LAUNCH 1
 #endif
 #ifndef PG8_SP2
-#define PG8_SP2 false
+#define PG8_SP2 true
+#endif
+#ifndef PG8_ALIGN
+#define PG8_ALIGN true
 #endif
 constexpr int N_PHASES = 10;
 __global__ void __launch_bounds__(NWAVES * 64, 2) mk_fwd(KP p) {
@@ -927,12 +985,16 @@
     PH(1) { REPBAR();
         pg8::Gemm g{XN, Win_t, DM, DM, DM}; pg8::StaticOrder S; S.init(MP, DIN, G, bx);
         EpiZ E{ZR, GT};
-        pg8::gemm_phase<EpiZ, pg8::StaticOrder, false, PG8_SP2>(lds, g, S, E);
+        pg8::gemm_phase<EpiZ, pg8::StaticOrder, PG8_ALIGN, PG8_SP2>(lds, g, S, E);
         for (int su = bx; su < 64; su += G) pg8::sub_gemm<1>(lds, g, STILE, su >> 2, (su >> 1) & 1, su & 1, E);
+        if (G > 64) { if (bx >= 64) p1_weights(p, lds, (bx - 64) * NWAVES + wave, (G - 64) * NWAVES, wave, lane); } else p1_weights(p, lds, bx * NWAVES + wave, G * NWAVES, wave, lane);
     }
     SEAM(1);
     PH(2) { REPBAR();
         state_copy(p, bx * NWAVES * 64 + tid, G * NWAVES * 64);
+        for (int su = bx; su < 64; su += G) {
+            const int g_ = su >> 4, q = su & 15; pg8::Gemm gw_{(const bf16*)(ws + WS_WBP) + 256 * g_, (const bf16*)(ws + WS_WPOOL) + (size_t)g_ * 65536, 256, DM, 256};
+            EpiW EW{Wcat_t + 1024 + 256 * g_}; pg8::sub_gemm<1>(lds, gw_, q >> 2, 0, (q >> 1) & 1, q & 1, EW); }
         for (int t = bx; t < NBATCH * 32; t += G) lru_task(p, lds, t >> 5, (t >> 1) & 15, t & 1, tid, lane, wave);
         for (int L = bx; L < 16 + NTILE * 4; L += G) {
             if (L < 16) lru_unit<true>(p, lds, STILE, L, tid, lane, wave);
@@ -943,14 +1005,14 @@
     PH(4) { REPBAR();
         pg8::Gemm g{HP, Wcat_t, 2048, 2048, 2048}; pg8::StaticOrder S; S.init(MP, DM, G, bx);
         EpiBr E{GT, MG};
-        pg8::gemm_phase<EpiBr, pg8::StaticOrder, false, PG8_SP2>(lds, g, S, E);
+        pg8::gemm_phase<EpiBr, pg8::StaticOrder, PG8_ALIGN, PG8_SP2>(lds, g, S, E);
         for (int su = bx; su < 16; su += G) pg8::sub_gemm<1>(lds, g, STILE, su >> 2, (su >> 1) & 1, su & 1, E);
     }
     if (IN(4) && IN(6)) xcd_barrier(bar);
     PH(6) { REPBAR();
         pg8::Gemm g{MG, Wout_t, DM, DM, DM}; pg8::StaticOrder S; S.init(MP, DM, G, bx);
         EpiRes<false> E{p.in[I_XP], p.in[I_XS], Y, XG2, p.in[I_NFFN], SSQ};
-        pg8::gemm_phase<EpiRes<false>, pg8::StaticOrder, false, PG8_SP2>(lds, g, S, E);
+        pg8::gemm_phase<EpiRes<false>, pg8::StaticOrder, PG8_ALIGN, PG8_SP2>(lds, g, S, E);
         for (int su = bx; su < 16; su += G) pg8::sub_gemm<1>(lds, g, STILE, su >> 2, (su >> 1) & 1, su & 1, E);
     }
     SEAM(6);
@@ -967,14 +1029,21 @@
           for (int su = bx; su < 48; su += G) pg8::sub_gemm<2>(lds, g, STILE, su >> 1, su & 1, 0, ES); }
     }
     SEAM(7);
+    const bool fuse_final = (G == 256);
     PH(8) { REPBAR();
         pg8::Gemm g{ACT, Wdn_t, DFF, DFF, DFF}; pg8::StaticOrder S; S.init(MP, DM, G, bx);
-        EpiRes<true> E{nullptr, nullptr, Y, nullptr, nullptr, SSQ2};
-        pg8::gemm_phase<EpiRes<true>, pg8::StaticOrder, false, PG8_SP2>(lds, g, S, E);
-        for (int su = bx; su < 16; su += G) pg8::sub_gemm<1>(lds, g, STILE, su >> 2, (su >> 1) & 1, su & 1, E);
-    }
-    SEAM(8);
-    PH(9) { REPBAR(); final_norm(p, vcu * NWAVES + wave, G * NWAVES, lane); }
+        if (fuse_final) {
+            EpiFinal E{Y, p.in[I_NFIN], SSQ2, ctl + CW_PANEL, ctl + CW_BAR + XB_TMO};
+            pg8::gemm_phase<EpiFinal, pg8::StaticOrder, true  , PG8_SP2>(lds, g, S, E);
+            for (int su = bx; su < 16; su += G) pg8::sub_gemm<1>(lds, g, STILE, su >> 2, (su >> 1) & 1, su & 1, E);
+        } else {
+            EpiRes<true> E{nullptr, nullptr, Y, nullptr, nullptr, SSQ2};
+            pg8::gemm_phase<EpiRes<true>, pg8::StaticOrder, PG8_ALIGN, PG8_SP2>(lds, g, S, E);
+            for (int su = bx; su < 16; su += G) pg8::sub_gemm<1>(lds, g, STILE, su >> 2, (su >> 1) & 1, su & 1, E);
+        }
+    }
+    if (!fuse_final) { SEAM(8);
+        PH(9) { REPBAR(); final_norm(p, vcu * NWAVES + wave, G * NWAVES, lane); } }
 #undef IN
 #undef SEAM
 }
```

Result: faster. 1.509 ms (-3.6%).
